# Optimization experiments

Hardware: AMD Instinct MI355X
Metric: run time of the kernel (lower is better)

The kernel has to match this reference:

```python
"""One inference step (prompt group + sample group) of a hybrid autoregressive decoder.

Per layer (sandwich RMSNorm, parallel branches merged by learned sigmoid gates):
  u = RMSNorm(x)
  [ret q | ret k | ret v | ret gate | mla q-latent | mla kv-latent | mla rope key | mem q | 3 branch gates] = u @ w_in
  A = retention with per-head decay gamma_h = 1 - 2^(-5-h), chunkwise recurrent form, per-head RMS norm,
      swish output gate, then w_ret_o (to D_MODEL)
  B = multi-head latent attention: RMSNorm'd q / kv latents, per-head no-rope part from the latent,
      one shared rotary key, softmax over the causal past, then w_mla_o (to D_MODEL)
  C = cross-attention (4 heads) into 256 memory tokens, then w_x_o (to D_MODEL)
  h = x + RMSNorm((sig(gA)*A + sig(gB)*B + sig(gC)*C) @ w_out)
  y = h + RMSNorm(SwiGLU(RMSNorm(h)))

Inputs:
  x_prompt (BATCH, SEQ, D_MODEL), positions 0..SEQ-1
  x_sample (DEC_BATCH, DEC_SEQ, D_MODEL), positions PAST_LEN..PAST_LEN+DEC_SEQ-1
  mem_prompt (BATCH, N_MEM, D_MODEL)
  cache_ckv (DEPTH, N_POOL, PAGE_SIZE, MLA_KV_LORA)   paged normalised kv latents
  cache_kpe (DEPTH, N_POOL, PAGE_SIZE, MLA_D_ROPE)    paged rotary keys
  page_table (DEC_BATCH, PAST_LEN // PAGE_SIZE) int32
  state_ret (DEPTH, DEC_BATCH, RET_HEADS, RET_DK, RET_DV) retention state after position PAST_LEN-1
  cache_mem_k, cache_mem_v (DEPTH, DEC_BATCH, N_MEM, X_HEADS, X_HD)
  followed by the weights (leading DEPTH axis).

Returns the tuple:
  y_prompt          (BATCH, SEQ, D_MODEL)
  y_sample          (DEC_BATCH, DEC_SEQ, D_MODEL)
  new_ckv_prompt    (DEPTH, BATCH, SEQ, MLA_KV_LORA)
  new_kpe_prompt    (DEPTH, BATCH, SEQ, MLA_D_ROPE)
  new_ckv_sample    (DEPTH, DEC_BATCH, DEC_SEQ, MLA_KV_LORA)   rows for positions PAST_LEN..
  new_kpe_sample    (DEPTH, DEC_BATCH, DEC_SEQ, MLA_D_ROPE)
  new_ret_prompt    (DEPTH, BATCH, RET_HEADS, RET_DK, RET_DV)
  new_ret_sample    (DEPTH, DEC_BATCH, RET_HEADS, RET_DK, RET_DV)
  new_mem_k_prompt  (DEPTH, BATCH, N_MEM, X_HEADS, X_HD)
  new_mem_v_prompt  (DEPTH, BATCH, N_MEM, X_HEADS, X_HD)
"""
import functools
import jax, jax.numpy as jnp
from jax import lax

D_MODEL = 1024
BATCH = 8
SEQ = 2048
DEPTH = 1
DEC_BATCH = 128
DEC_SEQ = 4
PAST_LEN = 8192
PAGE_SIZE = 128

RET_HEADS = 4
RET_DK = 128
RET_DV = 256
RET_CHUNK = 128
MLA_HEADS = 8
MLA_Q_LORA = 384
MLA_KV_LORA = 256
MLA_D_NOPE = 128
MLA_D_ROPE = 64
MLA_D_V = 128
MLA_Q_BLOCK = 128
N_MEM = 256
X_HEADS = 4
X_HD = 64
N_BRANCH = 3
D_FF = -(-8 * D_MODEL // (3 * 256)) * 256
ROPE_BASE = 10000.0
RMS_EPS = 1e-6
IN_SIZES = (RET_HEADS * RET_DK, RET_HEADS * RET_DK, RET_HEADS * RET_DV, RET_HEADS * RET_DV,
            MLA_Q_LORA, MLA_KV_LORA, MLA_D_ROPE, X_HEADS * X_HD, N_BRANCH * D_MODEL)
D_IN = (2 * RET_HEADS * RET_DK + 2 * RET_HEADS * RET_DV + MLA_Q_LORA + MLA_KV_LORA
        + MLA_D_ROPE + X_HEADS * X_HD + N_BRANCH * D_MODEL)


def rms_norm(x, g):
    xf = x.astype(jnp.float32)
    y = xf * lax.rsqrt(jnp.mean(xf * xf, axis=-1, keepdims=True) + RMS_EPS)
    return (y * g.astype(jnp.float32)).astype(x.dtype)


def rope(x, pos):
    half = x.shape[-1] // 2
    inv = ROPE_BASE ** (-jnp.arange(half, dtype=jnp.float32) / half)
    ang = pos.astype(jnp.float32)[:, None] * inv[None, :]
    cos, sin = jnp.cos(ang)[:, None, :], jnp.sin(ang)[:, None, :]
    xf = x.astype(jnp.float32)
    x1, x2 = xf[..., :half], xf[..., half:]
    return jnp.concatenate([x1 * cos - x2 * sin, x1 * sin + x2 * cos], axis=-1).astype(x.dtype)


def split_cols(z):
    out, off = [], 0
    for n in IN_SIZES:
        out.append(z[..., off:off + n])
        off += n
    return out


def ret_log_gamma():
    return jnp.log1p(-jnp.exp2(-5.0 - jnp.arange(RET_HEADS, dtype=jnp.float32)))


def retention_chunk(q, k, v, s):
    L = q.shape[2]
    lg = ret_log_gamma()
    i = jnp.arange(L, dtype=jnp.float32)
    diff = i[:, None] - i[None, :]
    decay = jnp.where(diff[None] >= 0, jnp.exp(jnp.maximum(diff, 0.0)[None] * lg[:, None, None]), 0.0)
    q_dec = jnp.exp((i[None, :] + 1.0) * lg[:, None])
    k_dec = jnp.exp((L - 1.0 - i[None, :]) * lg[:, None])
    inner = jnp.einsum('bhid,bhjd->bhij', q, k) * decay
    o = (jnp.einsum('bhij,bhje->bhie', inner, v)
         + jnp.einsum('bhid,bhde->bhie', q * q_dec[None, :, :, None], s))
    s_new = (s * jnp.exp(L * lg)[None, :, None, None]
             + jnp.einsum('bhjd,bhje->bhde', k * k_dec[None, :, :, None], v))
    return o, s_new


def retention_prompt(q, k, v):
    b, S = q.shape[:2]
    nc = S // RET_CHUNK

    def to_chunks(t):
        return t.reshape(b, nc, RET_CHUNK, RET_HEADS, t.shape[-1]).transpose(1, 0, 3, 2, 4)

    def step(s, xs):
        qc, kc, vc = xs
        o, s = retention_chunk(qc, kc, vc, s)
        return s, o

    s0 = jnp.zeros((b, RET_HEADS, RET_DK, RET_DV), jnp.float32)
    s_fin, o = lax.scan(step, s0, (to_chunks(q), to_chunks(k), to_chunks(v)))
    o = o.transpose(1, 0, 3, 2, 4).reshape(b, S, RET_HEADS, RET_DV)
    return o, s_fin


def retention_sample(q, k, v, s0):
    tr = lambda t: t.transpose(0, 2, 1, 3)
    o, s = retention_chunk(tr(q), tr(k), tr(v), s0)
    return tr(o), s


def mla_prompt_attend(q_lat, q_pe, ckv, kpe):
    b, S = q_lat.shape[:2]
    nb = S // MLA_Q_BLOCK
    scale = (MLA_D_NOPE + MLA_D_ROPE) ** -0.5
    kpos = jnp.arange(S)

    def blk(xs):
        ql, qp, start = xs
        s = jnp.einsum('bqhl,bkl->bhqk', ql, ckv) + jnp.einsum('bqhr,bkr->bhqk', qp, kpe)
        qpos = start + jnp.arange(MLA_Q_BLOCK)
        mask = kpos[None, :] <= qpos[:, None]
        s = jnp.where(mask, s.astype(jnp.float32) * scale, -jnp.inf)
        p = jax.nn.softmax(s, axis=-1).astype(ckv.dtype)
        return jnp.einsum('bhqk,bkl->bqhl', p, ckv)

    def to_blocks(t):
        return t.reshape(b, nb, MLA_Q_BLOCK, *t.shape[2:]).swapaxes(0, 1)

    o = lax.map(blk, (to_blocks(q_lat), to_blocks(q_pe), jnp.arange(nb) * MLA_Q_BLOCK))
    return o.swapaxes(0, 1).reshape(b, S, MLA_HEADS, MLA_KV_LORA)


def mla_sample_attend(q_lat, q_pe, ckv_new, kpe_new, ckv_past, kpe_past):
    T = q_lat.shape[1]
    P = ckv_past.shape[1]
    scale = (MLA_D_NOPE + MLA_D_ROPE) ** -0.5
    s_past = (jnp.einsum('bqhl,bkl->bhqk', q_lat, ckv_past)
              + jnp.einsum('bqhr,bkr->bhqk', q_pe, kpe_past)).astype(jnp.float32) * scale
    s_new = (jnp.einsum('bqhl,bkl->bhqk', q_lat, ckv_new)
             + jnp.einsum('bqhr,bkr->bhqk', q_pe, kpe_new)).astype(jnp.float32) * scale
    causal = jnp.arange(T)[None, :] <= jnp.arange(T)[:, None]
    s_new = jnp.where(causal, s_new, -jnp.inf)
    p = jax.nn.softmax(jnp.concatenate([s_past, s_new], axis=-1), axis=-1)
    p_past = p[..., :P].astype(ckv_past.dtype)
    p_new = p[..., P:].astype(ckv_new.dtype)
    return (jnp.einsum('bhqk,bkl->bqhl', p_past, ckv_past)
            + jnp.einsum('bhqk,bkl->bqhl', p_new, ckv_new))


def mem_kv(mem, p):
    b, m, _ = mem.shape
    mn = rms_norm(mem, p['norm_mem'])
    k = (mn @ p['w_mem_k']).reshape(b, m, X_HEADS, X_HD)
    v = (mn @ p['w_mem_v']).reshape(b, m, X_HEADS, X_HD)
    return k, v


def mem_attend(q, mk, mv):
    s = jnp.einsum('bshd,bmhd->bhsm', q, mk).astype(jnp.float32) * (X_HD ** -0.5)
    p = jax.nn.softmax(s, axis=-1).astype(mv.dtype)
    return jnp.einsum('bhsm,bmhd->bshd', p, mv)


def decoder_layer(x, pos, mem_k, mem_v, p, ret_fn, mla_fn):
    b, s, _ = x.shape
    u = rms_norm(x, p['norm_mix_pre'])
    rq, rk, rv, rg, cq, ckv, kpe, xq, gates = split_cols(u @ p['w_in'])

    rq = rope(rq.reshape(b, s, RET_HEADS, RET_DK), pos).astype(jnp.float32)
    rk = rope(rk.reshape(b, s, RET_HEADS, RET_DK), pos).astype(jnp.float32) * (RET_DK ** -0.5)
    rv = rv.reshape(b, s, RET_HEADS, RET_DV).astype(jnp.float32)
    o_ret, ret_state = ret_fn(rq, rk, rv)
    o_ret = o_ret * lax.rsqrt(jnp.mean(o_ret * o_ret, axis=-1, keepdims=True) + RMS_EPS)
    o_ret = (jax.nn.silu(rg.astype(jnp.float32)) * o_ret.reshape(b, s, RET_HEADS * RET_DV)).astype(x.dtype)
    a_ret = o_ret @ p['w_ret_o']

    cq = rms_norm(cq, p['norm_q_lat'])
    q = (cq @ p['w_uq']).reshape(b, s, MLA_HEADS, MLA_D_NOPE + MLA_D_ROPE)
    q_nope, q_pe = q[..., :MLA_D_NOPE], rope(q[..., MLA_D_NOPE:], pos)
    q_lat = jnp.einsum('bshd,hld->bshl', q_nope, p['w_uk'])
    ckv = rms_norm(ckv, p['norm_kv_lat'])
    kpe = rope(kpe[:, :, None, :], pos)[:, :, 0, :]
    o_lat = mla_fn(q_lat, q_pe, ckv, kpe)
    o_mla = jnp.einsum('bshl,hld->bshd', o_lat, p['w_uv']).reshape(b, s, MLA_HEADS * MLA_D_V)
    a_mla = o_mla @ p['w_mla_o']

    o_x = mem_attend(xq.reshape(b, s, X_HEADS, X_HD), mem_k, mem_v).reshape(b, s, X_HEADS * X_HD)
    a_x = o_x @ p['w_x_o']

    g = jax.nn.sigmoid(gates.astype(jnp.float32)).reshape(b, s, N_BRANCH, D_MODEL)
    mixed = (g[:, :, 0] * a_ret + g[:, :, 1] * a_mla + g[:, :, 2] * a_x).astype(x.dtype)
    h = x + rms_norm(mixed @ p['w_out'], p['norm_mix_post'])
    f = rms_norm(h, p['norm_ffn_pre'])
    f = (jax.nn.silu(f @ p['w_ffn_gate']) * (f @ p['w_ffn_up'])) @ p['w_ffn_down']
    y = h + rms_norm(f, p['norm_ffn_post'])
    return y, ret_state, ckv, kpe


def setup_inputs(seed: int = 0) -> dict:
    key = jax.random.key(seed)
    ks = jax.random.split(key, 32)
    n_pages = PAST_LEN // PAGE_SIZE
    n_used = DEC_BATCH * n_pages
    n_pool = n_used + max(1, n_used // 4)

    def nrm(i, shape, scale=1.0):
        return jax.random.normal(ks[i], shape, jnp.float32) * scale

    def gain(i, n):
        return 1.0 + nrm(i, (DEPTH, n), 0.05)

    page_table = jax.random.permutation(ks[5], n_pool)[:n_used].reshape(DEC_BATCH, n_pages).astype(jnp.int32)
    return {
        'x_prompt': nrm(0, (BATCH, SEQ, D_MODEL)),
        'x_sample': nrm(1, (DEC_BATCH, DEC_SEQ, D_MODEL)),
        'mem_prompt': nrm(2, (BATCH, N_MEM, D_MODEL)),
        'cache_ckv': nrm(3, (DEPTH, n_pool, PAGE_SIZE, MLA_KV_LORA)),
        'cache_kpe': nrm(4, (DEPTH, n_pool, PAGE_SIZE, MLA_D_ROPE)),
        'page_table': page_table,
        'state_ret': nrm(6, (DEPTH, DEC_BATCH, RET_HEADS, RET_DK, RET_DV), 0.5),
        'cache_mem_k': nrm(7, (DEPTH, DEC_BATCH, N_MEM, X_HEADS, X_HD)),
        'cache_mem_v': nrm(8, (DEPTH, DEC_BATCH, N_MEM, X_HEADS, X_HD)),
        'norm_mix_pre': gain(9, D_MODEL),
        'norm_mix_post': gain(10, D_MODEL),
        'norm_ffn_pre': gain(11, D_MODEL),
        'norm_ffn_post': gain(12, D_MODEL),
        'norm_mem': gain(13, D_MODEL),
        'norm_q_lat': gain(14, MLA_Q_LORA),
        'norm_kv_lat': gain(15, MLA_KV_LORA),
        'w_in': nrm(16, (DEPTH, D_MODEL, D_IN), D_MODEL ** -0.5),
        'w_uq': nrm(17, (DEPTH, MLA_Q_LORA, MLA_HEADS * (MLA_D_NOPE + MLA_D_ROPE)), MLA_Q_LORA ** -0.5),
        'w_uk': nrm(18, (DEPTH, MLA_HEADS, MLA_KV_LORA, MLA_D_NOPE), MLA_KV_LORA ** -0.5),
        'w_uv': nrm(19, (DEPTH, MLA_HEADS, MLA_KV_LORA, MLA_D_V), MLA_KV_LORA ** -0.5),
        'w_mem_k': nrm(20, (DEPTH, D_MODEL, X_HEADS * X_HD), D_MODEL ** -0.5),
        'w_mem_v': nrm(21, (DEPTH, D_MODEL, X_HEADS * X_HD), D_MODEL ** -0.5),
        'w_ret_o': nrm(22, (DEPTH, RET_HEADS * RET_DV, D_MODEL), (RET_HEADS * RET_DV) ** -0.5),
        'w_mla_o': nrm(23, (DEPTH, MLA_HEADS * MLA_D_V, D_MODEL), (MLA_HEADS * MLA_D_V) ** -0.5),
        'w_x_o': nrm(24, (DEPTH, X_HEADS * X_HD, D_MODEL), (X_HEADS * X_HD) ** -0.5),
        'w_out': nrm(25, (DEPTH, D_MODEL, D_MODEL), D_MODEL ** -0.5),
        'w_ffn_gate': nrm(26, (DEPTH, D_MODEL, D_FF), D_MODEL ** -0.5),
        'w_ffn_up': nrm(27, (DEPTH, D_MODEL, D_FF), D_MODEL ** -0.5),
        'w_ffn_down': nrm(28, (DEPTH, D_FF, D_MODEL), D_FF ** -0.5),
    }


def reference(x_prompt, x_sample, mem_prompt, cache_ckv, cache_kpe, page_table, state_ret,
              cache_mem_k, cache_mem_v, norm_mix_pre, norm_mix_post, norm_ffn_pre, norm_ffn_post,
              norm_mem, norm_q_lat, norm_kv_lat, w_in, w_uq, w_uk, w_uv, w_mem_k, w_mem_v,
              w_ret_o, w_mla_o, w_x_o, w_out, w_ffn_gate, w_ffn_up, w_ffn_down):
    db = x_sample.shape[0]
    past_len = page_table.shape[1] * cache_ckv.shape[2]
    pos_p = jnp.arange(x_prompt.shape[1])
    pos_s = past_len + jnp.arange(x_sample.shape[1])

    y_prompt, y_sample = x_prompt, x_sample
    ckv_p_l, kpe_p_l, ckv_s_l, kpe_s_l = [], [], [], []
    ret_p_l, ret_s_l, mk_p_l, mv_p_l = [], [], [], []
    for l in range(DEPTH):
        p = dict(norm_mix_pre=norm_mix_pre[l], norm_mix_post=norm_mix_post[l],
                 norm_ffn_pre=norm_ffn_pre[l], norm_ffn_post=norm_ffn_post[l],
                 norm_mem=norm_mem[l], norm_q_lat=norm_q_lat[l], norm_kv_lat=norm_kv_lat[l],
                 w_in=w_in[l], w_uq=w_uq[l], w_uk=w_uk[l], w_uv=w_uv[l],
                 w_mem_k=w_mem_k[l], w_mem_v=w_mem_v[l], w_ret_o=w_ret_o[l],
                 w_mla_o=w_mla_o[l], w_x_o=w_x_o[l], w_out=w_out[l],
                 w_ffn_gate=w_ffn_gate[l], w_ffn_up=w_ffn_up[l], w_ffn_down=w_ffn_down[l])

        mk_p, mv_p = mem_kv(mem_prompt, p)
        y_prompt, ret_p, ckv_p, kpe_p = decoder_layer(
            y_prompt, pos_p, mk_p, mv_p, p, retention_prompt, mla_prompt_attend)

        ckv_past = cache_ckv[l][page_table].reshape(db, past_len, MLA_KV_LORA)
        kpe_past = cache_kpe[l][page_table].reshape(db, past_len, MLA_D_ROPE)
        ret_fn = functools.partial(retention_sample, s0=state_ret[l].astype(jnp.float32))
        mla_fn = functools.partial(mla_sample_attend, ckv_past=ckv_past, kpe_past=kpe_past)
        y_sample, ret_s, ckv_s, kpe_s = decoder_layer(
            y_sample, pos_s, cache_mem_k[l], cache_mem_v[l], p, ret_fn, mla_fn)

        ckv_p_l.append(ckv_p)
        kpe_p_l.append(kpe_p)
        ckv_s_l.append(ckv_s)
        kpe_s_l.append(kpe_s)
        ret_p_l.append(ret_p.astype(x_prompt.dtype))
        ret_s_l.append(ret_s.astype(state_ret.dtype))
        mk_p_l.append(mk_p)
        mv_p_l.append(mv_p)

    new_ckv_prompt = jnp.stack(ckv_p_l)
    new_kpe_prompt = jnp.stack(kpe_p_l)
    new_ckv_sample = jnp.stack(ckv_s_l)
    new_kpe_sample = jnp.stack(kpe_s_l)
    new_ret_prompt = jnp.stack(ret_p_l)
    new_ret_sample = jnp.stack(ret_s_l)
    new_mem_k_prompt = jnp.stack(mk_p_l)
    new_mem_v_prompt = jnp.stack(mv_p_l)
    return (y_prompt, y_sample, new_ckv_prompt, new_kpe_prompt, new_ckv_sample, new_kpe_sample,
            new_ret_prompt, new_ret_sample, new_mem_k_prompt, new_mem_v_prompt)
```

## Files before the change

### kernel.hip

```cpp
#include <hip/hip_runtime.h>
#include <cstdio>
#include <cstdint>

#ifndef PROBE_DUP
#define PROBE_DUP -1
#endif
#ifndef PROBE_REP
#define PROBE_REP 4
#endif
#ifndef PROBE_SUB
#define PROBE_SUB 0xff
#endif
#ifndef MK_ONE_LAUNCH
#define MK_ONE_LAUNCH 1
#endif

#define LAS __attribute__((address_space(3)))
#define GAS __attribute__((address_space(1)))
#define DI __device__ __forceinline__
typedef float f32x4 __attribute__((ext_vector_type(4)));
typedef __bf16 bf16x2_t __attribute__((ext_vector_type(2)));
typedef float f32x2_t __attribute__((ext_vector_type(2)));
DI unsigned cvtpk(float lo, float hi) { f32x2_t v = {lo, hi}; bf16x2_t b = __builtin_convertvector(v, bf16x2_t); return __builtin_bit_cast(unsigned, b); }

namespace {
constexpr int DM = 1024, NB = 8, SEQ = 2048, NP = NB * SEQ, DB = 128, DS = 4, NS = DB * DS, NT = NP + NS;
constexpr int PAST = 8192, PAGE = 128, NPAGES = PAST / PAGE;
constexpr int RH = 4, RDK = 128, RDV = 256;
constexpr int MH = 8, QL = 384, KVL = 256, DNOPE = 128, DROPE = 64, DVH = 128, DQH = DNOPE + DROPE;
constexpr int NMEM = 256, XH = 4, XHD = 64;
constexpr int DFF = 2816, DIN = 7104, ZLD = 7168;
constexpr int C_RQ = 0, C_RK = 512, C_RV = 1024, C_RG = 2048, C_CQ = 3072, C_CKV = 3456, C_KPE = 3712, C_XQ = 3776, C_G = 4032;
constexpr float EPS = 1e-6f;
constexpr int NPOS = SEQ + DS;
constexpr int NTHREADS = 512, NWAVES = 8;
constexpr int LDS_BYTES = 147456;
constexpr int MISC_OFF = 147456 - 256;

constexpr size_t O_YP = 0, O_YS = O_YP + (size_t)NP * DM, O_CKVP = O_YS + (size_t)NS * DM, O_KPEP = O_CKVP + (size_t)NP * KVL,
                 O_CKVS = O_KPEP + (size_t)NP * DROPE, O_KPES = O_CKVS + (size_t)NS * KVL, O_RETP = O_KPES + (size_t)NS * DROPE,
                 O_RETS = O_RETP + (size_t)NB * RH * RDK * RDV, O_MKP = O_RETS + (size_t)DB * RH * RDK * RDV, O_MVP = O_MKP + (size_t)NB * NMEM * 256,
                 O_END = O_MVP + (size_t)NB * NMEM * 256;

constexpr size_t al256(size_t x) { return (x + 255) & ~(size_t)255; }
constexpr size_t WS_CTL = 0, CTL_BYTES = 1u << 20;
constexpr size_t WS_COSA = WS_CTL + CTL_BYTES;
constexpr size_t WS_SINA = WS_COSA + al256((size_t)NPOS * 64 * 4);
constexpr size_t WS_COSB = WS_SINA + al256((size_t)NPOS * 64 * 4);
constexpr size_t WS_SINB = WS_COSB + al256((size_t)NPOS * 32 * 4);
constexpr size_t WS_U = WS_SINB + al256((size_t)NPOS * 32 * 4);
constexpr size_t WS_MN = WS_U + (size_t)NT * DM * 4;
constexpr size_t WS_Z = WS_MN + (size_t)NB * NMEM * DM * 4;
constexpr size_t WS_RQ = WS_Z + (size_t)NT * ZLD * 4;
constexpr size_t WS_RK = WS_RQ + (size_t)NT * 512 * 4;
constexpr size_t WS_CQN = WS_RK + (size_t)NT * 512 * 4;
constexpr size_t WS_CKVN = WS_CQN + (size_t)NT * QL * 4;
constexpr size_t WS_KPER = WS_CKVN + (size_t)NT * KVL * 4;
constexpr size_t WS_Q = WS_KPER + (size_t)NT * DROPE * 4;
constexpr size_t WS_QLAT = WS_Q + (size_t)NT * 1536 * 4;
constexpr size_t WS_QPE = WS_QLAT + (size_t)NT * 2048 * 4;
constexpr size_t WS_ORET = WS_QPE + (size_t)NT * 512 * 4;
constexpr size_t WS_OLAT = WS_ORET + (size_t)NT * 1024 * 4;
constexpr size_t WS_OX = WS_OLAT + (size_t)NT * 2048 * 4;
constexpr size_t WS_OMLA = WS_OX + (size_t)NT * 256 * 4;
constexpr size_t WS_ORETN = WS_OMLA + (size_t)NT * 1024 * 4;
constexpr size_t WS_ARET = WS_ORETN + (size_t)NT * 1024 * 4;
constexpr size_t WS_AMLA = WS_ARET + (size_t)NT * 1024 * 4;
constexpr size_t WS_AX = WS_AMLA + (size_t)NT * 1024 * 4;
constexpr size_t WS_MIX = WS_AX + (size_t)NT * 1024 * 4;
constexpr size_t WS_HP = WS_MIX + (size_t)NT * 1024 * 4;
constexpr size_t WS_H = WS_HP + (size_t)NT * 1024 * 4;
constexpr size_t WS_F = WS_H + (size_t)NT * 1024 * 4;
constexpr size_t WS_GG = WS_F + (size_t)NT * 1024 * 4;
constexpr size_t WS_UP = WS_GG + (size_t)NT * DFF * 4;
constexpr size_t WS_ACT = WS_UP + (size_t)NT * DFF * 4;
constexpr size_t WS_FO = WS_ACT + (size_t)NT * DFF * 4;
constexpr size_t WS_F32_END = WS_FO + (size_t)NT * 1024 * 4;
constexpr size_t WS_WIN_T = al256(WS_F32_END);
constexpr size_t WS_WMKV_T = WS_WIN_T + (size_t)ZLD * 1024 * 2;
constexpr size_t WS_WUQ_T = WS_WMKV_T + (size_t)512 * 1024 * 2;
constexpr size_t WS_WRO_T = WS_WUQ_T + (size_t)1536 * 384 * 2;
constexpr size_t WS_WMO_T = WS_WRO_T + (size_t)1024 * 1024 * 2;
constexpr size_t WS_WXO_T = WS_WMO_T + (size_t)1024 * 1024 * 2;
constexpr size_t WS_WO_T = WS_WXO_T + (size_t)1024 * 256 * 2;
constexpr size_t WS_WGU_T = WS_WO_T + (size_t)1024 * 1024 * 2;
constexpr size_t WS_WD_T = WS_WGU_T + (size_t)5632 * 1024 * 2;
constexpr size_t WS_UB = WS_WD_T + (size_t)1024 * 2816 * 2;
constexpr size_t WS_MNB = WS_UB + (size_t)NT * 1024 * 2;
constexpr size_t WS_CQNB = WS_MNB + (size_t)2048 * 1024 * 2;
constexpr size_t WS_ORETNB = WS_CQNB + (size_t)NT * 384 * 2;
constexpr size_t WS_OMLAB = WS_ORETNB + (size_t)NT * 1024 * 2;
constexpr size_t WS_OXB = WS_OMLAB + (size_t)NT * 1024 * 2;
constexpr size_t WS_MIXB = WS_OXB + (size_t)NT * 256 * 2;
constexpr size_t WS_FB = WS_MIXB + (size_t)NT * 1024 * 2;
constexpr size_t WS_ACTB = WS_FB + (size_t)NT * 1024 * 2;
constexpr size_t WS_WUK_T = WS_ACTB + (size_t)NT * 2816 * 2;
constexpr size_t WS_WUV_T = WS_WUK_T + (size_t)1024 * 256 * 2;
constexpr size_t WS_CKVNB = WS_WUV_T + (size_t)1024 * 256 * 2;
constexpr size_t WS_KPERB = WS_CKVNB + (size_t)NT * 256 * 2;
constexpr size_t WS_XQB = WS_KPERB + (size_t)NT * 64 * 2;
constexpr size_t WS_MKB = WS_XQB + (size_t)NT * 256 * 2;
constexpr size_t WS_MVT = WS_MKB + (size_t)2048 * 256 * 2;
constexpr size_t WS_KN = WS_MVT + (size_t)2048 * 256 * 2;
constexpr size_t WS_VT = WS_KN + (size_t)NP * 1024 * 2;
constexpr size_t WS_QB = WS_VT + (size_t)NP * 1024 * 2;
constexpr size_t WS_RQT = WS_QB + (size_t)NT * 1536 * 2;
constexpr size_t WS_RKT = WS_RQT + (size_t)NP * 512 * 2;
constexpr size_t WS_RKTT = WS_RKT + (size_t)NP * 512 * 2;
constexpr size_t WS_RVT = WS_RKTT + (size_t)NP * 512 * 2;
constexpr size_t WS_UT = WS_RVT + (size_t)NT * 1024 * 2;
constexpr size_t WS_SPT = WS_UT + (size_t)512 * 32768 * 4;
constexpr size_t WS_QLATB = WS_SPT + (size_t)512 * 32768 * 2;
constexpr size_t WS_PO = WS_QLATB + (size_t)NS * 2048 * 2;
constexpr size_t WS_PML = WS_PO + (size_t)DB * 2 * 32 * 256 * 4;
constexpr size_t WS_PART = al256(WS_PML + (size_t)DB * 2 * 32 * 2 * 4);
constexpr size_t WS_QPEB_ = WS_PART + (size_t)11 * 512 * 1024 * 4;
constexpr size_t WS_QPEB = al256(WS_QPEB_ + 0 * WS_PML + (size_t)DB * 2 * 32 * 2 * 4);
constexpr size_t WS_SGB = WS_QPEB + (size_t)NT * 512 * 2;
constexpr size_t WS_SRGB = WS_SGB + (size_t)NT * 3072 * 2;
constexpr size_t WS_T0B = WS_SRGB + (size_t)NT * 1024 * 2;
constexpr size_t WS_T1B = WS_T0B + (size_t)NT * 1024 * 2;
constexpr size_t WS_WUKB = WS_T1B + (size_t)NT * 1024 * 2;
constexpr size_t WS_END = WS_WUKB + (size_t)8 * 256 * 128 * 2;

static_assert(WS_OMLAB == WS_ORETNB + (size_t)NT * 1024 * 2 && WS_OXB == WS_OMLAB + (size_t)NT * 1024 * 2 && WS_MIXB == WS_OXB + (size_t)NT * 256 * 2, "CATb = [o_ret_n | o_mla | o_x] rows of 2304");
static_assert(WS_WMO_T == WS_WRO_T + (size_t)1024 * 1024 * 2 && WS_WXO_T == WS_WMO_T + (size_t)1024 * 1024 * 2 && WS_WO_T == WS_WXO_T + (size_t)1024 * 256 * 2, "WcatT = [w_ret_o | w_mla_o | w_x_o]^T rows of 2304");
constexpr int CATLD = 2304;
constexpr int CW_BAR = 4096;

#define XB_TMO      128
#define XB_XCNT(j)  (256  + 64 * (j))
#define XB_XSUB(j)  (1280 + 64 * (j))
#define XB_XGEN(j)  (2304 + 64 * (j))
#define XB_TOP      3328
#define XB_TOPGEN   3392
#define XCD_BAR_WORDS 3456
#define XB_SPIN_CAP (1u << 25)

DI unsigned xb_ld(unsigned* p)              { return __hip_atomic_load(p, __ATOMIC_RELAXED, __HIP_MEMORY_SCOPE_AGENT); }
DI unsigned xb_add(unsigned* p, unsigned v) { return __hip_atomic_fetch_add(p, v, __ATOMIC_RELAXED, __HIP_MEMORY_SCOPE_AGENT); }
DI unsigned xb_xcc_id() { return (unsigned)__builtin_amdgcn_s_getreg((3 << 11) | 20) & 0xFu; }
#define XB_SPIN(cond, bar) do { unsigned _sp = 0; while (cond) { __builtin_amdgcn_s_sleep(1); \
    if ((++_sp & 255u) == 0u) { if (xb_ld(&(bar)[XB_TMO])) break; if (_sp > XB_SPIN_CAP) { atomicAdd(&(bar)[XB_TMO], 1u); break; } } } } while (0)

struct XcdBarrier { unsigned* bar; unsigned x; volatile LAS unsigned* st; };

DI XcdBarrier xcd_barrier_post(unsigned* bar, volatile LAS unsigned* st) {
    XcdBarrier b; b.bar = bar; b.x = xb_xcc_id(); b.st = st;
    if (threadIdx.x == 0) (void)xb_add(&bar[XB_XCNT(b.x)], 1u);
    return b;
}
DI void xcd_barrier_complete(unsigned* bar, unsigned x, unsigned& nloc, unsigned& nx) {
    const unsigned G = gridDim.x * gridDim.y * gridDim.z;
    unsigned sum, cnt, mine, sp = 0u;
    for (;;) {
        sum = 0u; cnt = 0u; mine = 0u;
#pragma unroll
        for (unsigned j = 0; j < 16; ++j) { const unsigned c = xb_ld(&bar[XB_XCNT(j)]); sum += c; cnt += (c > 0u) ? 1u : 0u; mine = (j == x) ? c : mine; }
        if (sum == G) break;
        __builtin_amdgcn_s_sleep(1);
        if ((++sp & 255u) == 0u) { if (xb_ld(&bar[XB_TMO])) break; if (sp > XB_SPIN_CAP) { atomicAdd(&bar[XB_TMO], 1u); break; } }
    }
    nloc = mine > 0u ? mine : 1u; nx = cnt > 0u ? cnt : 1u;
}
DI void xcd_barrier(const XcdBarrier& b) {
    asm volatile("s_waitcnt vmcnt(0)" ::: "memory");
    __syncthreads();
    if (threadIdx.x == 0) {
        unsigned* bar = b.bar;
        __builtin_amdgcn_s_waitcnt(0);
        unsigned nloc = b.st[0], nx = b.st[1];
        if (nloc == 0u) { xcd_barrier_complete(bar, b.x, nloc, nx); b.st[0] = nloc; b.st[1] = nx; }
        const unsigned old = xb_add(&bar[XB_XSUB(b.x)], 1u);
        const unsigned gen = old / nloc;
        if (old + 1u == (gen + 1u) * nloc) {
            __builtin_amdgcn_fence(__ATOMIC_RELEASE, "agent");
            asm volatile("s_waitcnt vmcnt(0)" ::: "memory");
            const unsigned og = xb_add(&bar[XB_TOP], 1u);
            const unsigned tg = og / nx;
            if (og + 1u == (tg + 1u) * nx) xb_add(&bar[XB_TOPGEN], 1u);
            else XB_SPIN(xb_ld(&bar[XB_TOPGEN]) == tg, bar);
            __builtin_amdgcn_fence(__ATOMIC_ACQUIRE, "agent");
            xb_add(&bar[XB_XGEN(b.x)], 1u);
            asm volatile("s_waitcnt vmcnt(0)" ::: "memory");
        } else {
            XB_SPIN(xb_ld(&bar[XB_XGEN(b.x)]) == gen, bar);
            __builtin_amdgcn_fence(__ATOMIC_ACQUIRE, "agent");
            asm volatile("s_waitcnt vmcnt(0)" ::: "memory");
        }
    }
    __syncthreads();
}

DI float wave_sum(float v) {
#pragma unroll
    for (int o = 1; o < 64; o <<= 1) v += __shfl_xor(v, o);
    return v;
}
DI float wave_max(float v) {
#pragma unroll
    for (int o = 1; o < 64; o <<= 1) v = fmaxf(v, __shfl_xor(v, o));
    return v;
}
DI float sigmoidf_(float x) { return 1.f / (1.f + expf(-x)); }
DI float siluf_(float x) { return x / (1.f + expf(-x)); }
DI f32x4 bf4_to_f32(unsigned lo, unsigned hi) { return (f32x4){__builtin_bit_cast(float, lo << 16), __builtin_bit_cast(float, lo & 0xffff0000u), __builtin_bit_cast(float, hi << 16), __builtin_bit_cast(float, hi & 0xffff0000u)}; }
DI int pos_index(int row) { return row < NP ? (row & (SEQ - 1)) : SEQ + ((row - NP) & (DS - 1)); }
DI float lg_gamma(int h) { return h == 0 ? -0.03174869831458027f : h == 1 ? -0.015748356968139112f : h == 2 ? -0.007843177461025892f : -0.003913899321136329f; }


namespace pg8 {
typedef unsigned short bf16_t;
typedef short bf16x8 __attribute__((ext_vector_type(8)));
typedef unsigned u32x4 __attribute__((ext_vector_type(4)));
typedef unsigned u32x2 __attribute__((ext_vector_type(2)));
constexpr int BM = 256, BK = 64, HALF = 128, HTB = HALF * BK * 2, STAGE_BYTES = 8 * HTB, NXCD = 8, WGM = 8;
__host__ __device__ __forceinline__ int lds_byte(int r, int c) { const int st = (r >> 4) * 2 + (c >> 5), rr = r & 15, cc = c & 31, ob = rr * 64 + cc * 2; return st * 1024 + (ob ^ (((ob >> 9) & 1) << 5)); }
__host__ __device__ __forceinline__ void stage_rc(int b, int& R, int& C) { const int st = b / 1024, sb = b % 1024, swz = sb ^ (((sb >> 9) & 1) << 5); R = (st >> 1) * 16 + swz / 64; C = (st & 1) * 32 + (swz % 64) / 2; }
__host__ __device__ __forceinline__ int perm32(int rho) { const int n = rho >> 4, i = rho & 15; return 8 * (i >> 2) + 4 * n + (i & 3); }
struct Unit { int pm, pn, ks; };
struct Gemm { const bf16_t* A; const bf16_t* Bt; int M, N, K, lda, ldb, ksl; };
struct StaticOrder {
    int nM, nN, nwg, G, c;
    __host__ __device__ void init(int M, int N, int G_, int c_) { nM = M / BM; nN = N / BM; nwg = nM * nN; G = G_; c = c_; }
    __host__ __device__ bool next(int i, Unit& u) const {
        const long L = (long)i * G + c; if (L >= nwg) return false;
        int wgid = (int)L; { const int q = nwg / NXCD, r = nwg % NXCD, xcd = wgid % NXCD, off = wgid / NXCD; wgid = (xcd < r ? xcd * (q + 1) : r * (q + 1) + (xcd - r) * q) + off; }
        const int nig = WGM * nN, gid = wgid / nig, fm = gid * WGM, gsz = (nM - fm) < WGM ? (nM - fm) : WGM;
        u.pm = fm + ((wgid % nig) % gsz); u.pn = (wgid % nig) / gsz; u.ks = 0; return true;
    }
    __device__ __forceinline__ void a_ready(const Unit&) const {}
    __device__ __forceinline__ void done(const Unit&) const {}
};
__device__ __forceinline__ unsigned cvt_pk_bf16(float lo, float hi) { return cvtpk(lo, hi); }
struct SplitOrder {
    int KS, c;
    __host__ __device__ bool next(int i, Unit& u) const { if (i != 0 || c >= 8 * KS) return false; const int tile = c / KS; u.ks = c % KS; u.pm = 64 + (tile >> 2); u.pn = tile & 3; return true; }
    __device__ __forceinline__ void a_ready(const Unit&) const {}
    __device__ __forceinline__ void done(const Unit&) const {}
};
struct EpiPart {
    static constexpr bool PERM = false, AFTER_DRAIN = false, HAS_MID = false;
    float* C;
    __device__ __forceinline__ void operator()(const f32x4 (&acc)[2][2][4][2], const Unit& u, int wr, int wc, int fr, int fq) const {
        const int row0 = (u.pm - 64) * BM + wr * 64 + fr, col0 = u.pn * BM + wc * 32 + 4 * fq; float* base = C + (size_t)u.ks * (512 * 1024);
#pragma unroll
        for (int ai = 0; ai < 2; ++ai)
#pragma unroll
            for (int m = 0; m < 4; ++m) { float* rowp = base + (size_t)(row0 + ai * HALF + m * 16) * 1024 + col0;
#pragma unroll
                for (int bj = 0; bj < 2; ++bj)
#pragma unroll
                    for (int n = 0; n < 2; ++n) *(f32x4*)(rowp + bj * HALF + n * 16) = acc[ai][bj][m][n]; }
    }
};
struct P1Order {
    StaticOrder so;
    __host__ __device__ void init(int G_, int c_) { so.init(64 * 256, 24 * 256, G_, c_); }
    __host__ __device__ bool next(int i, Unit& u) const {
        const long L = (long)i * so.G + so.c;
        if (L < 1536) { so.next(i, u); if (u.pn >= 4) u.pn += 4; return true; }
        u.ks = 0;
        if (L < 1536 + 56) { const int idx = (int)L - 1536; u.pm = 64 + idx / 28; u.pn = idx % 28; return true; }
        if (L < 1536 + 56 + 16) { const int idx = (int)L - 1592; u.pm = 66 + idx / 2; u.pn = 28 + idx % 2; return true; }
        return false;
    }
    __device__ __forceinline__ void a_ready(const Unit&) const {}
    __device__ __forceinline__ void done(const Unit&) const {}
};
struct EpiP1 {
    static constexpr bool PERM = true, AFTER_DRAIN = false, HAS_MID = false;
    bf16_t* Zp; int ldz; float* mk; float* mv; bf16_t* srg; bf16_t* sg; int c_rg, c_g;
    __device__ __forceinline__ void operator()(const f32x4 (&acc)[2][2][4][2], const Unit& u, int wr, int wc, int fr, int fq) const {
        if (u.pm >= 66) {
            float* base = (u.pn == 28) ? mk : mv; const int row0 = (u.pm - 66) * BM + wr * 64 + fr, col0 = wc * 32 + 8 * fq;
#pragma unroll
            for (int ai = 0; ai < 2; ++ai)
#pragma unroll
                for (int m = 0; m < 4; ++m) { float* rowp = base + (size_t)(row0 + ai * HALF + m * 16) * 256 + col0;
#pragma unroll
                    for (int bj = 0; bj < 2; ++bj) { *(f32x4*)(rowp + bj * HALF) = acc[ai][bj][m][0]; *(f32x4*)(rowp + bj * HALF + 4) = acc[ai][bj][m][1]; } }
            return;
        }
        const int row0 = u.pm * BM + wr * 64 + fr, col0 = u.pn * BM + wc * 32 + 8 * fq;
#pragma unroll
        for (int bj = 0; bj < 2; ++bj) { const int c = col0 + bj * HALF;
            if (c >= c_g + 3072) continue;
            const int kind = c >= c_g ? 2 : (c >= c_rg && c < c_rg + 1024) ? 1 : 0;
            bf16_t* dst = kind == 2 ? sg + (c - c_g) : kind == 1 ? srg + (c - c_rg) : Zp + c; const int ld = kind == 2 ? 3072 : kind == 1 ? 1024 : ldz;
#pragma unroll
            for (int ai = 0; ai < 2; ++ai)
#pragma unroll
                for (int m = 0; m < 4; ++m) { f32x4 v0 = acc[ai][bj][m][0], v1 = acc[ai][bj][m][1];
                    if (kind) {
#pragma unroll
                        for (int e = 0; e < 4; ++e) { const float s0 = __builtin_amdgcn_rcpf(1.f + __expf(-v0[e])), s1 = __builtin_amdgcn_rcpf(1.f + __expf(-v1[e]));        v0[e] = kind == 2 ? s0 : v0[e] * s0; v1[e] = kind == 2 ? s1 : v1[e] * s1; } }
                    u32x4 w; w.x = cvt_pk_bf16(v0[0], v0[1]); w.y = cvt_pk_bf16(v0[2], v0[3]); w.z = cvt_pk_bf16(v1[0], v1[1]); w.w = cvt_pk_bf16(v1[2], v1[3]);
                    *(u32x4*)(dst + (size_t)(row0 + ai * HALF + m * 16) * ld) = w; } }
    }
};
struct EpiF32S {
    static constexpr bool PERM = false, AFTER_DRAIN = false, HAS_MID = false;
    float* C; int ldc; int split_tiles; size_t split_stride;
    __device__ __forceinline__ void operator()(const f32x4 (&acc)[2][2][4][2], const Unit& u, int wr, int wc, int fr, int fq) const {
        int pn = u.pn; float* base = C; if (split_tiles) { const int t = pn / split_tiles; base += (size_t)t * split_stride; pn -= t * split_tiles; }
        const int row0 = u.pm * BM + wr * 64 + fr, col0 = pn * BM + wc * 32 + 4 * fq;
#pragma unroll
        for (int ai = 0; ai < 2; ++ai)
#pragma unroll
            for (int m = 0; m < 4; ++m) { float* rowp = base + (size_t)(row0 + ai * HALF + m * 16) * ldc + col0;
#pragma unroll
                for (int bj = 0; bj < 2; ++bj)
#pragma unroll
                    for (int n = 0; n < 2; ++n) *(f32x4*)(rowp + bj * HALF + n * 16) = acc[ai][bj][m][n]; }
    }
};
struct EpiBf16S {
    static constexpr bool PERM = true, AFTER_DRAIN = false, HAS_MID = false;
    bf16_t* O; int ldc;
    __device__ __forceinline__ void operator()(const f32x4 (&acc)[2][2][4][2], const Unit& u, int wr, int wc, int fr, int fq) const {
        const int row0 = u.pm * BM + wr * 64 + fr, col0 = u.pn * BM + wc * 32 + 8 * fq;
#pragma unroll
        for (int ai = 0; ai < 2; ++ai)
#pragma unroll
            for (int m = 0; m < 4; ++m) { bf16_t* rowp = O + (size_t)(row0 + ai * HALF + m * 16) * ldc + col0;
#pragma unroll
                for (int bj = 0; bj < 2; ++bj) { const f32x4 v0 = acc[ai][bj][m][0], v1 = acc[ai][bj][m][1];
                    u32x4 w; w.x = cvt_pk_bf16(v0[0], v0[1]); w.y = cvt_pk_bf16(v0[2], v0[3]); w.z = cvt_pk_bf16(v1[0], v1[1]); w.w = cvt_pk_bf16(v1[2], v1[3]);
                    *(u32x4*)(rowp + bj * HALF) = w; } }
    }
};
struct EpiSwiGLU {
    static constexpr bool PERM = true, AFTER_DRAIN = false, HAS_MID = false;
    bf16_t* O; int ldc;
    __device__ __forceinline__ void operator()(const f32x4 (&acc)[2][2][4][2], const Unit& u, int wr, int wc, int fr, int fq) const {
        const int row0 = u.pm * BM + wr * 64 + fr, col0 = u.pn * (BM / 2) + wc * 16 + 4 * fq;
#pragma unroll
        for (int ai = 0; ai < 2; ++ai)
#pragma unroll
            for (int m = 0; m < 4; ++m) { bf16_t* rowp = O + (size_t)(row0 + ai * HALF + m * 16) * ldc + col0;
#pragma unroll
                for (int bj = 0; bj < 2; ++bj) { const f32x4 v0 = acc[ai][bj][m][0], v1 = acc[ai][bj][m][1];
                    const float a0 = v0[0] * __builtin_amdgcn_rcpf(1.f + __expf(-v0[0])) * v0[1], a1 = v0[2] * __builtin_amdgcn_rcpf(1.f + __expf(-v0[2])) * v0[3];
                    const float a2 = v1[0] * __builtin_amdgcn_rcpf(1.f + __expf(-v1[0])) * v1[1], a3 = v1[2] * __builtin_amdgcn_rcpf(1.f + __expf(-v1[2])) * v1[3];
                    u32x2 w; w.x = cvt_pk_bf16(a0, a1); w.y = cvt_pk_bf16(a2, a3);
                    *(u32x2*)(rowp + bj * (HALF / 2)) = w; } }
    }
};
template <int MODE  > struct EpiGate {
    static constexpr bool PERM = true, AFTER_DRAIN = false, HAS_MID = false;
    const bf16_t* sg; const bf16_t* tin; bf16_t* tout; int ldc;
    __device__ __forceinline__ void operator()(const f32x4 (&acc)[2][2][4][2], const Unit& u, int wr, int wc, int fr, int fq) const {
        const int row0 = u.pm * BM + wr * 64 + fr, col0 = u.pn * BM + wc * 32 + 8 * fq;
#pragma unroll
        for (int ai = 0; ai < 2; ++ai)
#pragma unroll
            for (int m = 0; m < 4; ++m) { const size_t r = (size_t)(row0 + ai * HALF + m * 16);
#pragma unroll
                for (int bj = 0; bj < 2; ++bj) { const int c = col0 + bj * HALF;
                    const u32x4 gq = *(const u32x4*)(sg + r * 3072 + c); u32x4 tq = {0u, 0u, 0u, 0u}; if (MODE >= 1) tq = *(const u32x4*)(tin + r * ldc + c);
                    const f32x4 v0 = acc[ai][bj][m][0], v1 = acc[ai][bj][m][1]; u32x4 w;
#define EG_ONE(dst, x0, x1, gw_, tw_) { float a_ = (x0) * __builtin_bit_cast(float, (gw_) << 16), b_ = (x1) * __builtin_bit_cast(float, (gw_) & 0xffff0000u); \
                        if (MODE >= 1) { a_ += __builtin_bit_cast(float, (tw_) << 16); b_ += __builtin_bit_cast(float, (tw_) & 0xffff0000u); } dst = cvt_pk_bf16(a_, b_); }
                    EG_ONE(w.x, v0[0], v0[1], gq.x, tq.x) EG_ONE(w.y, v0[2], v0[3], gq.y, tq.y) EG_ONE(w.z, v1[0], v1[1], gq.z, tq.z) EG_ONE(w.w, v1[2], v1[3], gq.w, tq.w)
#undef EG_ONE
                    *(u32x4*)(tout + r * ldc + c) = w; } }
    }
};
struct EpiGate3 {
    static constexpr bool PERM = true, AFTER_DRAIN = false, HAS_MID = true;
    const bf16_t* sg; bf16_t* out; int ldc; int t1, t2;
    __device__ __forceinline__ void mid(f32x4 (&acc)[2][2][4][2], const Unit& u, int wr, int wc, int fr, int fq, int seam) const {
        int row0 = u.pm * BM + wr * 64 + fr, col0 = u.pn * BM + wc * 32 + 8 * fq;
        asm volatile("" : "+v"(row0), "+v"(col0));
#pragma unroll
        for (int ai = 0; ai < 2; ++ai)
#pragma unroll
            for (int m = 0; m < 4; ++m) { const bf16_t* gp = sg + (size_t)(row0 + ai * HALF + m * 16) * 3072 + seam * 1024 + col0;
#pragma unroll
                for (int bj = 0; bj < 2; ++bj) { const u32x4 ga = *(const u32x4*)(gp + bj * HALF), gb = *(const u32x4*)(gp + 1024 + bj * HALF);
#define EG3_R(a_, b_, hi_) (fmaxf(__builtin_bit_cast(float, (hi_) ? ((a_) & 0xffff0000u) : ((a_) << 16)), 1e-30f) * __builtin_amdgcn_rcpf(fmaxf(__builtin_bit_cast(float, (hi_) ? ((b_) & 0xffff0000u) : ((b_) << 16)), 1e-30f)))
                    acc[ai][bj][m][0][0] *= EG3_R(ga.x, gb.x, 0); acc[ai][bj][m][0][1] *= EG3_R(ga.x, gb.x, 1); acc[ai][bj][m][0][2] *= EG3_R(ga.y, gb.y, 0); acc[ai][bj][m][0][3] *= EG3_R(ga.y, gb.y, 1);
                    acc[ai][bj][m][1][0] *= EG3_R(ga.z, gb.z, 0); acc[ai][bj][m][1][1] *= EG3_R(ga.z, gb.z, 1); acc[ai][bj][m][1][2] *= EG3_R(ga.w, gb.w, 0); acc[ai][bj][m][1][3] *= EG3_R(ga.w, gb.w, 1);
#undef EG3_R
                } }
    }
    __device__ __forceinline__ void operator()(const f32x4 (&acc)[2][2][4][2], const Unit& u, int wr, int wc, int fr, int fq) const {
        const int row0 = u.pm * BM + wr * 64 + fr, col0 = u.pn * BM + wc * 32 + 8 * fq;
#pragma unroll
        for (int ai = 0; ai < 2; ++ai)
#pragma unroll
            for (int m = 0; m < 4; ++m) { const size_t r = (size_t)(row0 + ai * HALF + m * 16);
#pragma unroll
                for (int bj = 0; bj < 2; ++bj) { const int c = col0 + bj * HALF;
                    const u32x4 gq = *(const u32x4*)(sg + r * 3072 + 2048 + c); const f32x4 v0 = acc[ai][bj][m][0], v1 = acc[ai][bj][m][1]; u32x4 w;
#define EG3_G(g_, hi_) fmaxf(__builtin_bit_cast(float, (hi_) ? ((g_) & 0xffff0000u) : ((g_) << 16)), 1e-30f)
                    w.x = cvt_pk_bf16(v0[0] * EG3_G(gq.x, 0), v0[1] * EG3_G(gq.x, 1)); w.y = cvt_pk_bf16(v0[2] * EG3_G(gq.y, 0), v0[3] * EG3_G(gq.y, 1));
                    w.z = cvt_pk_bf16(v1[0] * EG3_G(gq.z, 0), v1[1] * EG3_G(gq.z, 1)); w.w = cvt_pk_bf16(v1[2] * EG3_G(gq.w, 0), v1[3] * EG3_G(gq.w, 1));
#undef EG3_G
                    *(u32x4*)(out + r * ldc + c) = w; } }
    }
};
template <class Epi, class Sched, bool ALIGN_EPI = false, bool SP2 = false>
__device__ __forceinline__ void gemm_phase(LAS unsigned char* lds, const Gemm g, const Sched& S, const Epi& E) {
    int tid_ = threadIdx.x; asm volatile("" : "+v"(tid_));
    const int tid = tid_, wid = __builtin_amdgcn_readfirstlane(tid >> 6), lane = tid & 63, wr = wid >> 2, wc = wid & 3, fr = lane & 15, fq = lane >> 4;
    const int K = g.K, nt = K / BK;
    unsigned voffA[2], voffB[2];
#pragma unroll
    for (int i = 0; i < 2; ++i) { int R, C; stage_rc(tid * 16 + i * 8192, R, C); const int Rb = Epi::PERM ? ((R & ~31) + perm32(R & 31)) : R;
        voffA[i] = (unsigned)(R * g.lda + C) * 2u; voffB[i] = (unsigned)(Rb * g.ldb + C) * 2u; }
    const size_t kstep = (size_t)(BK * 2);
    const size_t hstepA = (size_t)HALF * g.lda * 2, hstepB = (size_t)HALF * g.ldb * 2;
    const size_t tstepA = 2 * hstepA, tstepB = 2 * hstepB;
    const unsigned ldsw = (unsigned)wid * 1024u;
    const int aoff = lds_byte(wr * 64 + fr, fq * 8), boff = lds_byte(wc * 32 + fr, fq * 8);
#define PG8_SA(b, h) (((b) * 2 + (h)) * HTB)
#define PG8_SB(b, h) ((4 + (b) * 2 + (h)) * HTB)
#define PG8_STAGE(bufoff, gbase, voff) do { _Pragma("unroll") for (int _i = 0; _i < 2; ++_i) \
        __builtin_amdgcn_global_load_lds((const unsigned*)((const char*)(gbase) + (voff)[_i]), (LAS unsigned*)(lds + (bufoff) + ldsw + _i * 8192), 16, 0, 0); } while (0)
#define PG8_LDA(dst, b, h) do { _Pragma("unroll") for (int m = 0; m < 4; ++m) _Pragma("unroll") for (int k = 0; k < 2; ++k) dst[m][k] = *(const LAS bf16x8*)(lds + PG8_SA(b, h) + aoff + m * 2048 + k * 1024); } while (0)
#define PG8_LDB(dst, b, h) do { _Pragma("unroll") for (int n = 0; n < 2; ++n) _Pragma("unroll") for (int k = 0; k < 2; ++k) dst[n][k] = *(const LAS bf16x8*)(lds + PG8_SB(b, h) + boff + n * 2048 + k * 1024); } while (0)
#define PG8_MMA(ai, bj, At, Bt) do { __builtin_amdgcn_s_setprio(1); _Pragma("unroll") for (int m = 0; m < 4; ++m) _Pragma("unroll") for (int n = 0; n < 2; ++n) _Pragma("unroll") for (int k = 0; k < 2; ++k) \
        acc[ai][bj][m][n] = __builtin_amdgcn_mfma_f32_16x16x32_bf16(Bt[n][k], At[m][k], acc[ai][bj][m][n], 0, 0, 0); __builtin_amdgcn_s_setprio(0); } while (0)
#define PG8_WAIT_V(n) asm volatile("s_waitcnt vmcnt(" #n ")" ::: "memory")
#define PG8_WAIT_L(n) asm volatile("s_waitcnt lgkmcnt(" #n ")" ::: "memory")
#define PG8_BAR __builtin_amdgcn_s_barrier()
#define PG8_SCHED __builtin_amdgcn_sched_barrier(0)
    Unit cur, nxt; int ui = 0;
    if (!S.next(0, cur)) return;
    f32x4 acc[2][2][4][2];
#pragma unroll
    for (int a = 0; a < 2; ++a)
#pragma unroll
        for (int b = 0; b < 2; ++b)
#pragma unroll
            for (int m = 0; m < 4; ++m)
#pragma unroll
                for (int n = 0; n < 2; ++n) acc[a][b][m][n] = (f32x4){0.f, 0.f, 0.f, 0.f};
    bf16x8 At[4][2], B0[2][2], B1[2][2];
    const size_t kslb = (size_t)g.ksl * 2;
    const char* cA = (const char*)g.A + (size_t)cur.pm * tstepA + cur.ks * kslb; const char* cB = (const char*)g.Bt + (size_t)cur.pn * tstepB + cur.ks * kslb;
    S.a_ready(cur);
    if constexpr (SP2) {
        PG8_STAGE(PG8_SB(0, 0), cB, voffB); PG8_STAGE(PG8_SB(0, 1), cB + hstepB, voffB); PG8_STAGE(PG8_SA(0, 0), cA, voffA); PG8_STAGE(PG8_SA(0, 1), cA + hstepA, voffA);
        if (wr == 1) PG8_BAR;
        PG8_WAIT_V(2); PG8_BAR;
        PG8_STAGE(PG8_SB(1, 0), cB + kstep, voffB); PG8_STAGE(PG8_SA(1, 0), cA + kstep, voffA); PG8_STAGE(PG8_SB(1, 1), cB + hstepB + kstep, voffB);
        PG8_WAIT_V(6); PG8_BAR;
    } else {
        PG8_STAGE(PG8_SB(0, 0), cB, voffB); PG8_STAGE(PG8_SA(0, 0), cA, voffA); PG8_STAGE(PG8_SB(0, 1), cB + hstepB, voffB); PG8_STAGE(PG8_SA(0, 1), cA + hstepA, voffA);
        if (wr == 1) PG8_BAR;
        PG8_WAIT_V(4); PG8_BAR;
        PG8_STAGE(PG8_SB(1, 0), cB + kstep, voffB); PG8_STAGE(PG8_SA(1, 0), cA + kstep, voffA); PG8_STAGE(PG8_SB(1, 1), cB + hstepB + kstep, voffB);
        PG8_WAIT_V(6); PG8_BAR;
    }
    for (;;) {
        const bool has_next = S.next(ui + 1, nxt);
        const char* nA = has_next ? (const char*)g.A + (size_t)nxt.pm * tstepA + nxt.ks * kslb : cA; const char* nB = has_next ? (const char*)g.Bt + (size_t)nxt.pn * tstepB + nxt.ks * kslb : cB;
#pragma unroll 1
        for (int t = 0; t < nt; t += 2) {
            const bool last = (t == nt - 2);
            const char* a1 = cA + (size_t)(t + 1) * kstep;
            const char* a2 = last ? nA : cA + (size_t)(t + 2) * kstep; const char* b2 = last ? nB : cB + (size_t)(t + 2) * kstep;
            const char* a3 = a2 + kstep; const char* b3 = b2 + kstep;
            if (last && has_next) S.a_ready(nxt);
            if constexpr (Epi::HAS_MID) { if (t == E.t1 || t == E.t2) E.mid(acc, cur, wr, wc, fr, fq, t == E.t1 ? 0 : 1); }
            if constexpr (SP2) {
            PG8_LDB(B0, 0, 0); PG8_LDB(B1, 0, 1); PG8_SCHED; PG8_LDA(At, 0, 0); PG8_STAGE(PG8_SA(1, 1), a1 + hstepA, voffA);
            PG8_WAIT_V(8); PG8_WAIT_L(0); PG8_BAR; PG8_MMA(0, 0, At, B0); PG8_MMA(0, 1, At, B1); PG8_BAR; PG8_SCHED;
            PG8_LDA(At, 0, 1); PG8_STAGE(PG8_SB(0, 0), b2, voffB); PG8_STAGE(PG8_SB(0, 1), b2 + hstepB, voffB); PG8_STAGE(PG8_SA(0, 0), a2, voffA);
            PG8_WAIT_V(8); PG8_WAIT_L(0); PG8_BAR; PG8_MMA(1, 0, At, B0); PG8_MMA(1, 1, At, B1); PG8_BAR; PG8_SCHED;
            PG8_LDB(B0, 1, 0); PG8_LDB(B1, 1, 1); PG8_SCHED; PG8_LDA(At, 1, 0); PG8_STAGE(PG8_SA(0, 1), a2 + hstepA, voffA);
            PG8_WAIT_V(8); PG8_WAIT_L(0); PG8_BAR; PG8_MMA(0, 0, At, B0); PG8_MMA(0, 1, At, B1); PG8_BAR; PG8_SCHED;
            PG8_LDA(At, 1, 1); PG8_STAGE(PG8_SB(1, 0), b3, voffB); PG8_STAGE(PG8_SB(1, 1), b3 + hstepB, voffB); PG8_STAGE(PG8_SA(1, 0), a3, voffA);
            PG8_WAIT_V(8); PG8_WAIT_L(0); PG8_BAR; PG8_MMA(1, 0, At, B0); PG8_MMA(1, 1, At, B1); PG8_BAR; PG8_SCHED;
            } else {
            PG8_LDB(B0, 0, 0); PG8_SCHED; PG8_LDA(At, 0, 0); PG8_STAGE(PG8_SA(1, 1), a1 + hstepA, voffA);
            PG8_WAIT_L(8); PG8_BAR; PG8_WAIT_L(0); PG8_MMA(0, 0, At, B0); PG8_BAR; PG8_SCHED;
            PG8_LDB(B1, 0, 1); PG8_STAGE(PG8_SB(0, 0), b2, voffB);
            PG8_BAR; PG8_WAIT_L(0); PG8_MMA(0, 1, At, B1); PG8_BAR;
            PG8_LDA(At, 0, 1); PG8_STAGE(PG8_SA(0, 0), a2, voffA);
            PG8_BAR; PG8_WAIT_L(0); PG8_MMA(1, 0, At, B0); PG8_BAR; PG8_SCHED;
            PG8_STAGE(PG8_SB(0, 1), b2 + hstepB, voffB);
            PG8_WAIT_V(6); PG8_BAR; PG8_MMA(1, 1, At, B1); PG8_BAR;
            PG8_LDB(B0, 1, 0); PG8_SCHED; PG8_LDA(At, 1, 0); PG8_STAGE(PG8_SA(0, 1), a2 + hstepA, voffA);
            PG8_WAIT_L(8); PG8_BAR; PG8_WAIT_L(0); PG8_MMA(0, 0, At, B0); PG8_BAR; PG8_SCHED;
            PG8_LDB(B1, 1, 1); PG8_STAGE(PG8_SB(1, 0), b3, voffB);
            PG8_BAR; PG8_WAIT_L(0); PG8_MMA(0, 1, At, B1); PG8_BAR;
            PG8_LDA(At, 1, 1); PG8_STAGE(PG8_SA(1, 0), a3, voffA);
            PG8_BAR; PG8_WAIT_L(0); PG8_MMA(1, 0, At, B0); PG8_BAR; PG8_SCHED;
            PG8_STAGE(PG8_SB(1, 1), b3 + hstepB, voffB);
            PG8_WAIT_V(6); PG8_BAR; PG8_MMA(1, 1, At, B1); PG8_BAR;
            }
        }
        if constexpr (ALIGN_EPI) { if (wr == 0) PG8_BAR; }
        if constexpr (!Epi::AFTER_DRAIN) { E(acc, cur, wr, wc, fr, fq); S.done(cur); }
        if (!has_next) break;
#pragma unroll
        for (int a = 0; a < 2; ++a)
#pragma unroll
            for (int b = 0; b < 2; ++b)
#pragma unroll
                for (int m = 0; m < 4; ++m)
#pragma unroll
                    for (int n = 0; n < 2; ++n) acc[a][b][m][n] = (f32x4){0.f, 0.f, 0.f, 0.f};
        cur = nxt; cA = nA; cB = nB; ++ui;
        if constexpr (ALIGN_EPI) { if (wr == 1) PG8_BAR; }
    }
    PG8_WAIT_V(0);
    if constexpr (!ALIGN_EPI) { if (wr == 0) PG8_BAR; }
    PG8_BAR;
    if constexpr (Epi::AFTER_DRAIN) { E.fused(acc, cur, wr, wc, fr, fq, lds, wid, lane); S.done(cur); }
#undef PG8_SA
#undef PG8_SB
#undef PG8_STAGE
#undef PG8_LDA
#undef PG8_LDB
#undef PG8_MMA
#undef PG8_WAIT_V
#undef PG8_WAIT_L
#undef PG8_BAR
#undef PG8_SCHED
}
}
typedef unsigned short bf16_t;
DI unsigned pk2(float lo, float hi) { return pg8::cvt_pk_bf16(lo, hi); }
DI bf16_t f2bf(float f) { return (bf16_t)(pg8::cvt_pk_bf16(f, 0.f) & 0xffffu); }
DI void transpose_item(const float* W, int N, bf16_t* WT, int ldt, int row_off, int rmul, LAS float* scr, int item, int lane) {
    const int nblk = N / 32, kb = item / nblk, nb = item % nblk, k0 = 64 * kb, n0 = 32 * nb;
#pragma unroll 8
    for (int i = 0; i < 32; ++i) { const int kk = 2 * i + (lane >> 5); scr[kk * 33 + (lane & 31)] = W[(size_t)(k0 + kk) * N + n0 + (lane & 31)]; }
    asm volatile("s_waitcnt lgkmcnt(0)" ::: "memory");
    const int c = lane & 7;
#pragma unroll
    for (int j = 0; j < 4; ++j) { const int n = (lane >> 3) + 8 * j; const LAS float* sp = scr + (8 * c) * 33 + n;
        pg8::u32x4 o; o.x = pk2(sp[0 * 33], sp[1 * 33]); o.y = pk2(sp[2 * 33], sp[3 * 33]); o.z = pk2(sp[4 * 33], sp[5 * 33]); o.w = pk2(sp[6 * 33], sp[7 * 33]);
        *(pg8::u32x4*)(WT + (size_t)(row_off + rmul * (n0 + n)) * ldt + k0 + 8 * c) = o; }
    asm volatile("s_waitcnt lgkmcnt(0)" ::: "memory");
}
DI void transpose_w(const float* W, int K, int N, bf16_t* WT, int ldt, int row_off, LAS float* scr, int gw, int NGW, int lane, int& rot, int rmul = 1) {
    const int nitems = (K / 64) * (N / 32);
    int first = gw - (rot % NGW); if (first < 0) first += NGW;
    for (int it = first; it < nitems; it += NGW) transpose_item(W, N, WT, ldt, row_off, rmul, scr, it, lane);
    rot += nitems;
}

struct Args {
    const float* in[29]; float* out; unsigned char* ws; int ph_lo, ph_hi, sub, pad;
};

DI unsigned short f2bf_raw(float f) { unsigned u = __builtin_bit_cast(unsigned, f); return (unsigned short)((u + 0x7fffu + ((u >> 16) & 1u)) >> 16); }
DI void sgemm_naive(LAS float* lds, const float* __restrict__ A, int lda, const float* __restrict__ B, long sbk, long sbn,
                    float* __restrict__ C, int ldc, int M, int N, int K, int bid, int G, unsigned short* Cb = nullptr) {
    LAS float* As = lds;
    LAS float* Bs = lds + 16 * 132;
    const int tid = threadIdx.x, tx = tid & 15, ty = tid >> 4;
    const int ntn = N / 64, ntiles = (M / 128) * ntn;
    for (int t = bid; t < ntiles; t += G) {
        const int m0 = (t / ntn) * 128, n0 = (t % ntn) * 64;
        float acc[4][4];
#pragma unroll
        for (int i = 0; i < 4; ++i)
#pragma unroll
            for (int j = 0; j < 4; ++j) acc[i][j] = 0.f;
        for (int k0 = 0; k0 < K; k0 += 16) {
            {
                const int r = tid >> 2, kq = (tid & 3) * 4;
                const float4 v = *(const float4*)(A + (size_t)(m0 + r) * lda + k0 + kq);
                As[(kq + 0) * 132 + r] = v.x; As[(kq + 1) * 132 + r] = v.y; As[(kq + 2) * 132 + r] = v.z; As[(kq + 3) * 132 + r] = v.w;
            }
#pragma unroll
            for (int i = 0; i < 2; ++i) {
                const int idx = tid + i * 512, kk = idx >> 6, nn = idx & 63;
                Bs[kk * 64 + nn] = B[(size_t)(k0 + kk) * sbk + (size_t)(n0 + nn) * sbn];
            }
            __syncthreads();
#pragma unroll
            for (int kk = 0; kk < 16; ++kk) {
                const f32x4 a = *(const LAS f32x4*)(As + kk * 132 + ty * 4);
                const f32x4 b = *(const LAS f32x4*)(Bs + kk * 64 + tx * 4);
                const float av[4] = {a.x, a.y, a.z, a.w}, bv[4] = {b.x, b.y, b.z, b.w};
#pragma unroll
                for (int i = 0; i < 4; ++i)
#pragma unroll
                    for (int j = 0; j < 4; ++j) acc[i][j] += av[i] * bv[j];
            }
            __syncthreads();
        }
#pragma unroll
        for (int i = 0; i < 4; ++i) {
            float4 o; o.x = acc[i][0]; o.y = acc[i][1]; o.z = acc[i][2]; o.w = acc[i][3];
            if (Cb) { unsigned short* cb = Cb + (size_t)(m0 + ty * 4 + i) * ldc + n0 + tx * 4; cb[0] = f2bf_raw(o.x); cb[1] = f2bf_raw(o.y); cb[2] = f2bf_raw(o.z); cb[3] = f2bf_raw(o.w); }
            else *(float4*)(C + (size_t)(m0 + ty * 4 + i) * ldc + n0 + tx * 4) = o;
        }
    }
}

template <int DQK, int DV, bool V_IN_K, int MODE, class KV, class QF>
DI void attn_naive(LAS float* lds, const KV& kv, int nk_loop, const QF& qf, bool active, int limit, float scale, float lg, int tq, float* optr) {
    constexpr int KS = DQK + 1;
    constexpr int VS = V_IN_K ? KS : DV;
    LAS float* Ks = lds;
    LAS float* Vs = V_IN_K ? Ks : (lds + 64 * KS);
    LAS float* qs = lds + 64 * KS + (V_IN_K ? 0 : 64 * DV);
    LAS float* ps = qs + 8 * DQK;
    static_assert((64 * KS + (V_IN_K ? 0 : 64 * DV) + 8 * DQK + 8 * 64) * 4 <= MISC_OFF, "attn_naive LDS");
    const int tid = threadIdx.x, lane = tid & 63, w = tid >> 6;
    __syncthreads();
    for (int d = lane; d < DQK; d += 64) qs[w * DQK + d] = active ? qf(d) : 0.f;
    float m = -INFINITY, l = 0.f;
    float acc[DV / 64];
#pragma unroll
    for (int c = 0; c < DV / 64; ++c) acc[c] = 0.f;
    for (int base = 0; base < nk_loop; base += 64) {
        __syncthreads();
        for (int idx = tid; idx < 64 * DQK; idx += NTHREADS) { const int j = idx / DQK, d = idx - j * DQK, key = base + j; Ks[j * KS + d] = key < nk_loop ? kv.k(key, d) : 0.f; }
        if (!V_IN_K) for (int idx = tid; idx < 64 * DV; idx += NTHREADS) { const int j = idx / DV, e = idx - j * DV, key = base + j; Vs[j * DV + e] = key < nk_loop ? kv.v(key, e) : 0.f; }
        __syncthreads();
        const int key = base + lane; const bool valid = active && key <= limit && key < nk_loop;
        float s = 0.f;
        for (int d = 0; d < DQK; ++d) s += qs[w * DQK + d] * Ks[lane * KS + d];
        float p;
        if (MODE == 0) {
            s *= scale;
            const float cm = wave_max(valid ? s : -INFINITY);
            const float mn = fmaxf(m, cm);
            const float alpha = (mn == -INFINITY) ? 1.f : expf(m - mn);
            p = valid ? expf(s - mn) : 0.f;
            l = l * alpha + wave_sum(p);
#pragma unroll
            for (int c = 0; c < DV / 64; ++c) acc[c] *= alpha;
            m = mn;
        } else {
            p = valid ? s * expf((float)(tq - key) * lg) : 0.f;
        }
        ps[w * 64 + lane] = p;
        __syncthreads();
        for (int j = 0; j < 64; ++j) { const float pj = ps[w * 64 + j];
#pragma unroll
            for (int c = 0; c < DV / 64; ++c) acc[c] += pj * Vs[j * VS + lane + 64 * c]; }
    }
    if (active) {
#pragma unroll
        for (int c = 0; c < DV / 64; ++c) optr[lane + 64 * c] = (MODE == 0) ? acc[c] / l : acc[c];
    }
}

struct KvMlaPrompt { const float* ckvn; const float* kper; int b;
    DI float k(int key, int d) const { const size_t row = (size_t)b * SEQ + key; return d < KVL ? ckvn[row * KVL + d] : kper[row * DROPE + (d - KVL)]; }
    DI float v(int, int) const { return 0.f; } };
struct KvMlaSample { const float* ckvn; const float* kper; const float* cckv; const float* ckpe; const int* pt; int b;
    DI float k(int key, int d) const {
        if (key < PAST) { const size_t r = (size_t)pt[b * NPAGES + (key >> 7)] * PAGE + (key & (PAGE - 1)); return d < KVL ? cckv[r * KVL + d] : ckpe[r * DROPE + (d - KVL)]; }
        const size_t row = (size_t)NP + b * DS + (key - PAST); return d < KVL ? ckvn[row * KVL + d] : kper[row * DROPE + (d - KVL)]; }
    DI float v(int, int) const { return 0.f; } };
struct KvRet { const float* rk; const float* z; int b, h;
    DI float k(int key, int d) const { return rk[((size_t)b * SEQ + key) * 512 + h * RDK + d]; }
    DI float v(int key, int e) const { return z[((size_t)b * SEQ + key) * ZLD + C_RV + h * RDV + e]; } };
struct KvMem { const float* mk; const float* mv; int b, h;
    DI float k(int key, int d) const { return mk[(((size_t)b * NMEM + key) * XH + h) * XHD + d]; }
    DI float v(int key, int e) const { return mv[(((size_t)b * NMEM + key) * XH + h) * XHD + e]; } };


typedef float f32x16 __attribute__((ext_vector_type(16)));
typedef short bf16x8 __attribute__((ext_vector_type(8)));
typedef short s16x4 __attribute__((ext_vector_type(4)));
typedef unsigned u32x4_t __attribute__((ext_vector_type(4)));
typedef unsigned u32x2_t __attribute__((ext_vector_type(2)));
DI int crow(int i, int h) { return (i & 3) + 8 * (i >> 2) + 4 * h; }
#define MFMA32(a, b, c) __builtin_amdgcn_mfma_f32_32x32x16_bf16((a), (b), (c), 0, 0, 0)
template <int DQK, int DV, bool CAUSAL, class Src>
DI void flash_unit(LAS unsigned char* lds, const Src& src, int qpos0, int ntiles, bf16_t* O, int ldo, float c2) {
    constexpr int KP = DQK + 8, VP = 68, KS = DQK / 16, NBLK = DV / 32;
    constexpr int KBYTES = 64 * KP * 2, VBYTES = DV * VP * 2, BUF = KBYTES + VBYTES;
    constexpr int D8 = DQK / 8, NPK = (64 * D8) / NTHREADS, NPV = (DV * 8) / NTHREADS;
    static_assert((64 * D8) % NTHREADS == 0 && (DV * 8) % NTHREADS == 0 && 2 * BUF <= 131072, "flash_unit geometry");
    const int tid = threadIdx.x, lane = tid & 63, w = __builtin_amdgcn_readfirstlane(tid >> 6), l31 = lane & 31, h = lane >> 5;
    bf16x8 qf[KS];
#pragma unroll
    for (int s_ = 0; s_ < KS; ++s_) qf[s_] = src.qfrag(32 * w + l31, s_, h);
    f32x16 o[NBLK];
#pragma unroll
    for (int b = 0; b < NBLK; ++b)
#pragma unroll
        for (int i = 0; i < 16; ++i) o[b][i] = 0.f;
    float m = -INFINITY, lsum = 0.f;
    u32x4_t kreg[NPK], vreg[NPV];
#define FL_LOAD(t_) do { _Pragma("unroll") for (int i_ = 0; i_ < NPK; ++i_) { const int p_ = tid + i_ * NTHREADS; kreg[i_] = src.kpiece(64 * (t_) + p_ / D8, p_ % D8); } \
                         _Pragma("unroll") for (int i_ = 0; i_ < NPV; ++i_) { const int p_ = tid + i_ * NTHREADS; vreg[i_] = src.vpiece(p_ >> 3, 64 * (t_) + 8 * (p_ & 7)); } } while (0)
#define FL_STORE(buf_) do { _Pragma("unroll") for (int i_ = 0; i_ < NPK; ++i_) { const int p_ = tid + i_ * NTHREADS; *(LAS u32x4_t*)(lds + (buf_) * BUF + ((p_ / D8) * KP + (p_ % D8) * 8) * 2) = kreg[i_]; } \
                          _Pragma("unroll") for (int i_ = 0; i_ < NPV; ++i_) { const int p_ = tid + i_ * NTHREADS; LAS unsigned char* a_ = lds + (buf_) * BUF + KBYTES + ((p_ >> 3) * VP + (p_ & 7) * 8) * 2; \
                              *(LAS u32x2_t*)a_ = (u32x2_t){vreg[i_].x, vreg[i_].y}; *(LAS u32x2_t*)(a_ + 8) = (u32x2_t){vreg[i_].z, vreg[i_].w}; } } while (0)
    __syncthreads();
    FL_LOAD(0); FL_STORE(0);
    __syncthreads();
    const int qmine = qpos0 + 32 * w + l31, qlast = qpos0 + 32 * w + 31;
    for (int t = 0; t < ntiles; ++t) {
        const int buf = t & 1;
        if (t + 1 < ntiles) FL_LOAD(t + 1);
        if (!CAUSAL || 64 * t <= qlast) {
            const LAS unsigned char* kb_ = lds + buf * BUF; const LAS unsigned char* vb_ = kb_ + KBYTES;
            f32x16 st[2];
#pragma unroll
            for (int kb = 0; kb < 2; ++kb) {
#pragma unroll
                for (int i = 0; i < 16; ++i) st[kb][i] = 0.f;
#pragma unroll
                for (int g_ = 0; g_ < KS / 4; ++g_) { bf16x8 kf[4];
#pragma unroll
                    for (int j = 0; j < 4; ++j) kf[j] = *(const LAS bf16x8*)(kb_ + ((32 * kb + l31) * KP + 16 * (4 * g_ + j) + 8 * h) * 2);
#pragma unroll
                    for (int j = 0; j < 4; ++j) st[kb] = MFMA32(kf[j], qf[4 * g_ + j], st[kb]);
                    __builtin_amdgcn_sched_barrier(0); }
            }
            if (CAUSAL && 64 * t + 63 > qpos0 + 32 * w) {
#pragma unroll
                for (int kb = 0; kb < 2; ++kb)
#pragma unroll
                    for (int i = 0; i < 16; ++i) { const int key = 64 * t + 32 * kb + crow(i, h); st[kb][i] = key <= qmine ? st[kb][i] : -INFINITY; }
            }
            float mx = -INFINITY;
#pragma unroll
            for (int kb = 0; kb < 2; ++kb)
#pragma unroll
                for (int i = 0; i < 16; ++i) mx = fmaxf(mx, st[kb][i]);
            mx = fmaxf(mx, __shfl_xor(mx, 32));
            const float mn = fmaxf(m, mx);
            { const float alpha = __builtin_amdgcn_exp2f((m - mn) * c2);
                lsum *= alpha;
#pragma unroll
                for (int b = 0; b < NBLK; ++b)
#pragma unroll
                    for (int i = 0; i < 16; ++i) o[b][i] *= alpha;
                m = mn;
            }
            const float nmc = -mn * c2;
            float ps = 0.f;
#pragma unroll
            for (int kb = 0; kb < 2; ++kb)
#pragma unroll
                for (int i = 0; i < 16; ++i) { const float p = __builtin_amdgcn_exp2f(__builtin_fmaf(st[kb][i], c2, nmc)); st[kb][i] = p; ps += p; }
            lsum += ps;
            bf16x8 pf[4];
#pragma unroll
            for (int ks = 0; ks < 4; ++ks) { const int kb = ks >> 1, s2 = ks & 1; u32x4_t pk;
                pk.x = cvtpk(st[kb][8 * s2 + 0], st[kb][8 * s2 + 1]); pk.y = cvtpk(st[kb][8 * s2 + 2], st[kb][8 * s2 + 3]);
                pk.z = cvtpk(st[kb][8 * s2 + 4], st[kb][8 * s2 + 5]); pk.w = cvtpk(st[kb][8 * s2 + 6], st[kb][8 * s2 + 7]); pf[ks] = __builtin_bit_cast(bf16x8, pk); }
            __builtin_amdgcn_sched_barrier(0);
#pragma unroll
            for (int b = 0; b < NBLK; ++b) { bf16x8 vf[4];
#pragma unroll
                for (int ks = 0; ks < 4; ++ks) { const LAS unsigned char* a_ = vb_ + ((32 * b + l31) * VP + 16 * ks + 4 * h) * 2;
                    const s16x4 lo = *(const LAS s16x4*)a_, hi = *(const LAS s16x4*)(a_ + 16);
                    vf[ks] = __builtin_shufflevector(lo, hi, 0, 1, 2, 3, 4, 5, 6, 7); }
#pragma unroll
                for (int ks = 0; ks < 4; ++ks) o[b] = MFMA32(vf[ks], pf[ks], o[b]);
                __builtin_amdgcn_sched_barrier(0); }
        }
        if (t + 1 < ntiles) FL_STORE(buf ^ 1);
        __syncthreads();
    }
#undef FL_LOAD
#undef FL_STORE
    lsum += __shfl_xor(lsum, 32);
    const float inv = 1.f / lsum;
    bf16_t* orow = O + (size_t)(32 * w + l31) * ldo;
#pragma unroll
    for (int b = 0; b < NBLK; ++b)
#pragma unroll
        for (int g = 0; g < 4; ++g) { u32x2_t pk; pk.x = cvtpk(o[b][4 * g + 0] * inv, o[b][4 * g + 1] * inv); pk.y = cvtpk(o[b][4 * g + 2] * inv, o[b][4 * g + 3] * inv);
            *(u32x2_t*)(orow + 32 * b + 8 * g + 4 * h) = pk; }
}
struct SrcMlaP { const bf16_t* kn; const bf16_t* kpe; const bf16_t* vt; const bf16_t* qraw; const bf16_t* qpe; int b, hh; size_t row0;
    DI bf16x8 qfrag(int r, int s_, int h8) const { return s_ < 8 ? *(const bf16x8*)(qraw + (row0 + r) * 1536 + hh * DQH + 16 * s_ + 8 * h8) : *(const bf16x8*)(qpe + (row0 + r) * 512 + hh * DROPE + 16 * (s_ - 8) + 8 * h8); }
    DI u32x4_t kpiece(int key, int d8) const { const size_t row = (size_t)b * SEQ + key;
        return d8 < 16 ? *(const u32x4_t*)(kn + row * 1024 + hh * DNOPE + d8 * 8) : *(const u32x4_t*)(kpe + row * DROPE + (d8 - 16) * 8); }
    DI u32x4_t vpiece(int dv, int key0) const { return *(const u32x4_t*)(vt + (size_t)(hh * DVH + dv) * NP + (size_t)b * SEQ + key0); } };
struct SrcMemP { const bf16_t* mk; const bf16_t* mvt; const bf16_t* xq; int b, hh; size_t row0;
    DI bf16x8 qfrag(int r, int s_, int h8) const { return *(const bf16x8*)(xq + (row0 + r) * ZLD + hh * XHD + 16 * s_ + 8 * h8); }
    DI u32x4_t kpiece(int key, int d8) const { return *(const u32x4_t*)(mk + ((size_t)b * NMEM + key) * 256 + hh * XHD + d8 * 8); }
    DI u32x4_t vpiece(int dv, int key0) const { return *(const u32x4_t*)(mvt + (size_t)(hh * XHD + dv) * (NB * NMEM) + (size_t)b * NMEM + key0); } };


typedef short v4i16_t __attribute__((ext_vector_type(4)));
DI s16x4 vtr(const LAS unsigned char* p) { return __builtin_bit_cast(s16x4, __builtin_amdgcn_ds_read_tr16_b64_v4i16((LAS v4i16_t*)p)); }
constexpr int MS_NSPLIT = 2, MS_KEYS = PAST / MS_NSPLIT, MS_TILES = MS_KEYS / 64;
DI void mla_sample_unit(LAS unsigned char* lds, const float* __restrict__ cckv, const float* __restrict__ ckpe, const int* __restrict__ pt,
                        const bf16_t* __restrict__ QLATb, const bf16_t* __restrict__ QPEb, float* __restrict__ PO, float* __restrict__ PML, int b, int split, float c2) {
    constexpr int KP = 328, KBYTES = 64 * KP * 2, SP = 68;
    LAS float* Sc = (LAS float*)(lds + 2 * KBYTES);
    const int tid = threadIdx.x, lane = tid & 63, w = __builtin_amdgcn_readfirstlane(tid >> 6), l31 = lane & 31, hh = lane >> 5, l15 = lane & 15, g4 = lane >> 4;
    const int kg = w >> 1, qg = w & 1;
    bf16x8 qf[10];
    { const int qi = 16 * qg + l15, t = qi >> 3, head = qi & 7;
      const bf16_t* ql = QLATb + (size_t)(b * DS + t) * 2048 + head * KVL + 8 * g4;
      const bf16_t* qp = QPEb + (size_t)(NP + b * DS + t) * 512 + head * DROPE + 8 * g4;
#pragma unroll
      for (int s_ = 0; s_ < 8; ++s_) qf[s_] = *(const bf16x8*)(ql + 32 * s_);
#pragma unroll
      for (int s_ = 0; s_ < 2; ++s_) qf[8 + s_] = *(const bf16x8*)(qp + 32 * s_); }
    f32x16 o;
#pragma unroll
    for (int i = 0; i < 16; ++i) o[i] = 0.f;
    float m = -INFINITY, lsum = 0.f;
    f32x4 crA[8], prA[2], crB[8], prB[2];
    const unsigned voffc = (unsigned)(((tid >> 6) * KVL + 4 * (tid & 63)) * 4), voffp = (unsigned)(((tid >> 4) * DROPE + 4 * (tid & 15)) * 4);
#define MS_LOAD(t_, CR_, PR_) do { const int key0_ = split * MS_KEYS + 64 * (t_); const int pg_ = __builtin_amdgcn_readfirstlane(pt[b * NPAGES + (key0_ >> 7)]); \
        const size_t rowb_ = (size_t)pg_ * PAGE + (key0_ & (PAGE - 1)); const char* cb_ = (const char*)(cckv + rowb_ * KVL); const char* pb_ = (const char*)(ckpe + rowb_ * DROPE); \
        _Pragma("unroll") for (int i_ = 0; i_ < 8; ++i_) CR_[i_] = __builtin_nontemporal_load((const f32x4*)(cb_ + (size_t)i_ * (8 * KVL * 4) + voffc)); \
        _Pragma("unroll") for (int i_ = 0; i_ < 2; ++i_) PR_[i_] = __builtin_nontemporal_load((const f32x4*)(pb_ + (size_t)i_ * (32 * DROPE * 4) + voffp)); } while (0)
#define MS_STORE(buf_, CR_, PR_) do { \
        _Pragma("unroll") for (int i_ = 0; i_ < 8; ++i_) { const int pc_ = tid + i_ * NTHREADS; *(LAS u32x2_t*)(lds + (buf_) * KBYTES + ((pc_ >> 6) * KP + 4 * (pc_ & 63)) * 2) = (u32x2_t){cvtpk(CR_[i_][0], CR_[i_][1]), cvtpk(CR_[i_][2], CR_[i_][3])}; } \
        _Pragma("unroll") for (int i_ = 0; i_ < 2; ++i_) { const int pc_ = tid + i_ * NTHREADS; *(LAS u32x2_t*)(lds + (buf_) * KBYTES + ((pc_ >> 4) * KP + KVL + 4 * (pc_ & 15)) * 2) = (u32x2_t){cvtpk(PR_[i_][0], PR_[i_][1]), cvtpk(PR_[i_][2], PR_[i_][3])}; } } while (0)
    __syncthreads();
    MS_LOAD(0, crA, prA); MS_LOAD(1, crB, prB); MS_STORE(0, crA, prA); MS_LOAD(2, crA, prA);
    __syncthreads();
    const int q4 = (lane & 15) >> 2, p4 = lane & 3, blk = (lane >> 4) & 1;
    auto tile = [&](const int buf) __attribute__((always_inline)) {
        const LAS unsigned char* kb_ = lds + buf * KBYTES;
        {   f32x4 s4 = {0.f, 0.f, 0.f, 0.f};
            const LAS unsigned char* kr_ = kb_ + ((16 * kg + l15) * KP + 8 * g4) * 2;
#pragma unroll
            for (int g_ = 0; g_ < 2; ++g_) { bf16x8 kf[5];
#pragma unroll
                for (int j = 0; j < 5; ++j) kf[j] = *(const LAS bf16x8*)(kr_ + 64 * (5 * g_ + j));
#pragma unroll
                for (int j = 0; j < 5; ++j) s4 = __builtin_amdgcn_mfma_f32_16x16x32_bf16(kf[j], qf[5 * g_ + j], s4, 0, 0, 0); }
            *(LAS f32x4*)(Sc + (16 * qg + l15) * SP + 16 * kg + 4 * g4) = s4; }
        __syncthreads();
        f32x4 sv[8];
#pragma unroll
        for (int i = 0; i < 8; ++i) sv[i] = *(const LAS f32x4*)(Sc + l31 * SP + 8 * i + 4 * hh);
        float mx = -INFINITY;
#pragma unroll
        for (int i = 0; i < 8; ++i) mx = fmaxf(mx, fmaxf(fmaxf(sv[i][0], sv[i][1]), fmaxf(sv[i][2], sv[i][3])));
        mx = fmaxf(mx, __shfl_xor(mx, 32));
        const float mn = fmaxf(m, mx);
        if (__builtin_amdgcn_ballot_w64(mn > m) != 0ull) {
            const float alpha = __builtin_amdgcn_exp2f((m - mn) * c2);
            lsum *= alpha;
#pragma unroll
            for (int i = 0; i < 16; ++i) o[i] *= alpha;
            m = mn;
        }
        const float nmc = -mn * c2;
        float ps = 0.f;
#pragma unroll
        for (int i = 0; i < 8; ++i)
#pragma unroll
            for (int e = 0; e < 4; ++e) { const float p = __builtin_amdgcn_exp2f(__builtin_fmaf(sv[i][e], c2, nmc)); sv[i][e] = p; ps += p; }
        lsum += ps;
#pragma unroll
        for (int ks = 0; ks < 4; ++ks) { const LAS unsigned char* a_ = kb_ + ((16 * ks + 4 * hh + q4) * KP + 32 * w + 16 * blk + 4 * p4) * 2;
            const s16x4 lo = vtr(a_), hi = vtr(a_ + 8 * KP * 2);
            const bf16x8 vf = __builtin_shufflevector(lo, hi, 0, 1, 2, 3, 4, 5, 6, 7); u32x4_t pk;
            pk.x = cvtpk(sv[2 * ks][0], sv[2 * ks][1]); pk.y = cvtpk(sv[2 * ks][2], sv[2 * ks][3]);
            pk.z = cvtpk(sv[2 * ks + 1][0], sv[2 * ks + 1][1]); pk.w = cvtpk(sv[2 * ks + 1][2], sv[2 * ks + 1][3]);
            o = MFMA32(vf, __builtin_bit_cast(bf16x8, pk), o); }
    };
    static_assert(MS_TILES % 2 == 0 && MS_TILES >= 4 && 2 * KBYTES + 32 * SP * 4 <= MISC_OFF, "mla_sample_unit pipeline");
#pragma unroll 1
    for (int t = 0; t < MS_TILES; t += 2) {
        tile(0);
        MS_STORE(1, crB, prB);
        if (t + 3 < MS_TILES) MS_LOAD(t + 3, crB, prB);
        __syncthreads();
        tile(1);
        if (t + 2 < MS_TILES) { MS_STORE(0, crA, prA); }
        if (t + 4 < MS_TILES) MS_LOAD(t + 4, crA, prA);
        __syncthreads();
    }
#undef MS_LOAD
#undef MS_STORE
    lsum += __shfl_xor(lsum, 32);
    const int item = b * MS_NSPLIT + split;
    if (w == 0 && lane < 32) { PML[(item * 32 + lane) * 2] = m * c2; PML[(item * 32 + lane) * 2 + 1] = lsum; }
#pragma unroll
    for (int i = 0; i < 16; ++i) PO[((size_t)item * 32 + l31) * KVL + 32 * w + crow(i, hh)] = o[i];
}


DI void ret_fused_phase(LAS unsigned char* lds, const bf16_t* __restrict__ RQt, const bf16_t* __restrict__ RKt, const bf16_t* __restrict__ RVT, bf16_t* __restrict__ ORETb, float* __restrict__ state_out, int bid, int G) {
    constexpr int PITCH = 136, KT_B = 128 * PITCH * 2, VT_B = 32 * PITCH * 2, NCH = SEQ / 128;
    int tid_ = threadIdx.x; asm volatile("" : "+v"(tid_));
    const int tid = tid_, lane = tid & 63, w = __builtin_amdgcn_readfirstlane(tid >> 6), l31 = lane & 31, hh = lane >> 5;
    const int ib = w < 4 ? 3 - (w >> 1) : (w >> 1) - 2, kh = w & 1;
    const int q4 = (lane & 15) >> 2, p4 = lane & 3, blk = (lane >> 4) & 1;
    LAS unsigned char* Kt = lds; LAS unsigned char* Vt = lds + KT_B; LAS unsigned char* SPl = Vt + VT_B; LAS float* RED = (LAS float*)(SPl + VT_B);
    static_assert(KT_B + 2 * VT_B + 4 * 16 * 64 * 4 <= MISC_OFF, "ret_fused_phase LDS");
    for (int v = bid; v < NB * RH * 8; v += G) {
        const int it = ((v & 7) * 4 + (v >> 6)) * 8 + ((v >> 3) & 7);
        const int ds = it & 7, h = (it >> 3) & 3, b = it >> 5; const float g128 = __expf(128.f * lg_gamma(h));
        f32x16 S;
#pragma unroll
        for (int i = 0; i < 16; ++i) S[i] = 0.f;
        u32x4_t kregA[4], vregA, kregB[4], vregB;
        const unsigned voffk = (unsigned)(((tid >> 4) * 512 + 8 * (tid & 15)) * 2), voffv = (unsigned)(((tid >> 4) * NT + 8 * (tid & 15)) * 2), voffq = (unsigned)((l31 * 512 + 8 * hh) * 2), voffo = (unsigned)((l31 * 1024 + 4 * hh) * 2);
#define RF_LOAD(c_, kreg, vreg) do { const size_t tok0_ = (size_t)b * SEQ + (c_) * 128; const char* kb_ = (const char*)(RKt + tok0_ * 512 + h * RDK); \
            _Pragma("unroll") for (int i_ = 0; i_ < 4; ++i_) kreg[i_] = *(const u32x4_t*)(kb_ + (size_t)i_ * (32 * 512 * 2) + voffk); \
            vreg = *(const u32x4_t*)((const char*)(RVT + (size_t)(h * RDV + 32 * ds) * NT + tok0_) + voffv); } while (0)
#define RF_LOADQ(c_, Q_) do { const char* qb_ = (const char*)(RQt + ((size_t)b * SEQ + (c_) * 128 + 32 * ib) * 512 + h * RDK + 64 * kh); _Pragma("unroll") for (int s_ = 0; s_ < 4; ++s_) Q_[s_] = *(const bf16x8*)(qb_ + 32 * s_ + voffq); } while (0)
        bf16x8 qf[4], qfnA[4], qfnB[4];
        RF_LOAD(0, kregA, vregA); RF_LOADQ(0, qfnA); RF_LOAD(1, kregB, vregB); RF_LOADQ(1, qfnB);
        __syncthreads();
        for (int i = tid; i < VT_B / 16; i += NTHREADS) *(LAS u32x4_t*)(SPl + i * 16) = (u32x4_t){0u, 0u, 0u, 0u};
        u32x2_t opk[2] = {{0u, 0u}, {0u, 0u}};
#define RF_FLUSH(c_) do { char* ob_ = (char*)(ORETb + ((size_t)b * SEQ + (c_) * 128 + 32 * ib) * 1024 + h * RDV + 32 * ds + 16 * kh); \
            *(u32x2_t*)(ob_ + voffo) = opk[0]; *(u32x2_t*)(ob_ + 16 + voffo) = opk[1]; } while (0)
        auto chunk = [&](const int c, u32x4_t (&kreg)[4], u32x4_t& vreg, bf16x8 (&qfn)[4]) __attribute__((always_inline)) {
#pragma unroll
            for (int i = 0; i < 4; ++i) { const int p = tid + i * NTHREADS; *(LAS u32x4_t*)(Kt + ((p >> 4) * PITCH + 8 * (p & 15)) * 2) = kreg[i]; }
            *(LAS u32x4_t*)(Vt + ((tid >> 4) * PITCH + 8 * (tid & 15)) * 2) = vreg;
#pragma unroll
            for (int s_ = 0; s_ < 4; ++s_) qf[s_] = qfn[s_];
            __syncthreads();
            RF_FLUSH(c > 0 ? c - 1 : 0);
            { const int cn = c + 2 < NCH ? c + 2 : NCH - 1; RF_LOAD(cn, kreg, vreg); RF_LOADQ(cn, qfn); }
            f32x16 o;
#pragma unroll
            for (int i = 0; i < 16; ++i) o[i] = 0.f;
#pragma unroll 1
            for (int jb = 0; jb <= ib; ++jb) {
                f32x16 x;
#pragma unroll
                for (int i = 0; i < 16; ++i) x[i] = 0.f;
#pragma unroll
                for (int s_ = 0; s_ < 4; ++s_) { const bf16x8 kf = *(const LAS bf16x8*)(Kt + ((32 * jb + l31) * PITCH + 64 * kh + 16 * s_ + 8 * hh) * 2); x = MFMA32(kf, qf[s_], x); }
                if (jb == ib) {
#pragma unroll
                    for (int i = 0; i < 16; ++i) x[i] = (crow(i, hh) <= l31) ? x[i] : 0.f;
                }
#pragma unroll
                for (int s2 = 0; s2 < 2; ++s2) {
                    u32x4_t pk; pk.x = cvtpk(x[8 * s2 + 0], x[8 * s2 + 1]); pk.y = cvtpk(x[8 * s2 + 2], x[8 * s2 + 3]); pk.z = cvtpk(x[8 * s2 + 4], x[8 * s2 + 5]); pk.w = cvtpk(x[8 * s2 + 6], x[8 * s2 + 7]);
                    const LAS unsigned char* vp = Vt + (l31 * PITCH + 32 * jb + 16 * s2 + 4 * hh) * 2;
                    const s16x4 lo = *(const LAS s16x4*)vp, hi = *(const LAS s16x4*)(vp + 16);
                    o = MFMA32(__builtin_shufflevector(lo, hi, 0, 1, 2, 3, 4, 5, 6, 7), __builtin_bit_cast(bf16x8, pk), o); }
            }
#pragma unroll
            for (int s_ = 0; s_ < 4; ++s_) { const bf16x8 sf = *(const LAS bf16x8*)(SPl + (l31 * PITCH + 64 * kh + 16 * s_ + 8 * hh) * 2); o = MFMA32(sf, qf[s_], o); }
#pragma unroll
            for (int i = 0; i < 8; ++i) RED[((ib * 2 + kh) * 8 + i) * 64 + lane] = kh ? o[i] : o[8 + i];
            if (w < 4) {
                f32x16 u;
#pragma unroll
                for (int i = 0; i < 16; ++i) u[i] = 0.f;
#pragma unroll
                for (int s_ = 0; s_ < 8; ++s_) { const LAS unsigned char* a_ = Kt + ((16 * s_ + 4 * hh + q4) * PITCH + 32 * w + 16 * blk + 4 * p4) * 2;
                    const s16x4 alo = vtr(a_), ahi = vtr(a_ + 8 * PITCH * 2);
                    const LAS unsigned char* vp = Vt + (l31 * PITCH + 16 * s_ + 4 * hh) * 2;
                    const s16x4 blo = *(const LAS s16x4*)vp, bhi = *(const LAS s16x4*)(vp + 16);
                    u = MFMA32(__builtin_shufflevector(alo, ahi, 0, 1, 2, 3, 4, 5, 6, 7), __builtin_shufflevector(blo, bhi, 0, 1, 2, 3, 4, 5, 6, 7), u); }
#pragma unroll
                for (int i = 0; i < 16; ++i) S[i] = S[i] * g128 + u[i];
            }
            __syncthreads();
#pragma unroll
            for (int g = 0; g < 2; ++g) { const LAS float* rp = RED + ((ib * 2 + (kh ^ 1)) * 8 + 4 * g) * 64 + lane;
                const float o0 = (kh ? o[8 + 4 * g + 0] : o[4 * g + 0]) + rp[0], o1 = (kh ? o[8 + 4 * g + 1] : o[4 * g + 1]) + rp[64], o2 = (kh ? o[8 + 4 * g + 2] : o[4 * g + 2]) + rp[128], o3 = (kh ? o[8 + 4 * g + 3] : o[4 * g + 3]) + rp[192];
                opk[g] = (u32x2_t){cvtpk(o0, o1), cvtpk(o2, o3)}; }
            if (w < 4) {
#pragma unroll
                for (int g = 0; g < 4; ++g) *(LAS u32x2_t*)(SPl + (l31 * PITCH + 32 * w + 8 * g + 4 * hh) * 2) = (u32x2_t){cvtpk(S[4 * g + 0] * g128, S[4 * g + 1] * g128), cvtpk(S[4 * g + 2] * g128, S[4 * g + 3] * g128)};
            }
                };
        static_assert(NCH % 2 == 0, "chunk pairs");
#pragma unroll 1
        for (int c = 0; c < NCH; c += 2) { chunk(c, kregA, vregA, qfnA); chunk(c + 1, kregB, vregB, qfnB); }
        RF_FLUSH(NCH - 1);
#undef RF_LOAD
#undef RF_LOADQ
#undef RF_FLUSH
        if (w < 4) {
            float* so = state_out + ((size_t)(b * RH + h) * RDK + 32 * w) * RDV + 32 * ds + l31;
#pragma unroll
            for (int i = 0; i < 16; ++i) so[(size_t)crow(i, hh) * RDV] = S[i];
        }
    }
}

struct QPtr { const float* p; DI float operator()(int d) const { return p[d]; } };
struct QMla { const float* ql; const float* qp; DI float operator()(int d) const { return d < KVL ? ql[d] : qp[d - KVL]; } };
DI void rms_row(const float* x, const float* g, float* o, int n, int lane) {
    float s = 0.f;
    for (int i = lane; i < n; i += 64) { const float v = x[i]; s += v * v; }
    const float r = rsqrtf(wave_sum(s) / (float)n + EPS);
    for (int i = lane; i < n; i += 64) o[i] = x[i] * r * g[i];
}

DI void rms_row_bf16(const float* x, const float* g, bf16_t* o, int n, int lane) {
    float s = 0.f;
    for (int i = lane; i < n; i += 64) { const float v = x[i]; s += v * v; }
    const float r = rsqrtf(wave_sum(s) / (float)n + EPS);
    for (int i = lane; i < n; i += 64) o[i] = f2bf(x[i] * r * g[i]);
}
#define GEMM_PHASE(EPI, ...) pg8::gemm_phase<EPI, pg8::StaticOrder, true, true>(__VA_ARGS__)
#define GEMM_SPLIT(...) pg8::gemm_phase<pg8::EpiPart, pg8::SplitOrder, true, true>(__VA_ARGS__)
__global__ void __launch_bounds__(NTHREADS, 2) fwd_kernel(Args args) {
    extern __shared__ __attribute__((aligned(16))) unsigned char lds_raw[];
    LAS unsigned char* ldsb = (LAS unsigned char*)lds_raw;
    LAS float* lds = (LAS float*)ldsb;
    volatile LAS unsigned* MISC = (volatile LAS unsigned*)(ldsb + MISC_OFF);
    const int tid = threadIdx.x, lane = tid & 63, wave = tid >> 6;
    const int G = gridDim.x, bid = blockIdx.x;
    const int gw = bid * NWAVES + wave, NGW = G * NWAVES;
    unsigned char* ws = args.ws;
    float* out = args.out;
    const int lo = args.ph_lo, hi = args.ph_hi;

    if (tid < 64) MISC[tid] = 0u;
    __syncthreads();
    XcdBarrier bar; bar.bar = (unsigned*)(ws + WS_CTL) + CW_BAR; bar.x = 0; bar.st = MISC;
    if (hi - lo > 1) bar = xcd_barrier_post((unsigned*)(ws + WS_CTL) + CW_BAR, MISC);
#define IN(k) (lo <= (k) && (k) < hi)
#define PHASE_IDS int tid_l_ = threadIdx.x; asm volatile("" : "+v"(tid_l_)); const int tid = tid_l_, lane = tid & 63, wave = tid >> 6, gw = bid * NWAVES + wave; (void)tid; (void)lane; (void)wave; (void)gw;
#define SEAM(k) do { if (IN(k) && IN((k) + 1)) xcd_barrier(bar); } while (0)

#define x_prompt ((const float*)(args.in[0]))
#define x_sample ((const float*)(args.in[1]))
#define mem_prompt ((const float*)(args.in[2]))
#define cache_ckv ((const float*)(args.in[3]))
#define cache_kpe ((const float*)(args.in[4]))
#define page_table ((const int*)args.in[5])
#define state_ret ((const float*)(args.in[6]))
#define cache_mem_k ((const float*)(args.in[7]))
#define cache_mem_v ((const float*)(args.in[8]))
#define g_mix_pre ((const float*)(args.in[9]))
#define g_mix_post ((const float*)(args.in[10]))
#define g_ffn_pre ((const float*)(args.in[11]))
#define g_ffn_post ((const float*)(args.in[12]))
#define g_mem ((const float*)(args.in[13]))
#define g_qlat ((const float*)(args.in[14]))
#define g_kvlat ((const float*)(args.in[15]))
#define w_in ((const float*)(args.in[16]))
#define w_uq ((const float*)(args.in[17]))
#define w_uk ((const float*)(args.in[18]))
#define w_uv ((const float*)(args.in[19]))
#define w_mem_k ((const float*)(args.in[20]))
#define w_mem_v ((const float*)(args.in[21]))
#define w_ret_o ((const float*)(args.in[22]))
#define w_mla_o ((const float*)(args.in[23]))
#define w_x_o ((const float*)(args.in[24]))
#define w_out ((const float*)(args.in[25]))
#define w_gate ((const float*)(args.in[26]))
#define w_up ((const float*)(args.in[27]))
#define w_down ((const float*)(args.in[28]))
#define COSA ((float*)(ws + WS_COSA))
#define SINA ((float*)(ws + WS_SINA))
#define COSB ((float*)(ws + WS_COSB))
#define SINB ((float*)(ws + WS_SINB))
#define U ((float*)(ws + WS_U))
#define MN ((float*)(ws + WS_MN))
#define Zb ((bf16_t*)(ws + WS_Z))
#define RQ ((float*)(ws + WS_RQ))
#define RK ((float*)(ws + WS_RK))
#define CQN ((float*)(ws + WS_CQN))
#define CKVN ((float*)(ws + WS_CKVN))
#define KPER ((float*)(ws + WS_KPER))
#define Q ((float*)(ws + WS_Q))
#define QLAT ((float*)(ws + WS_QLAT))
#define QPE ((float*)(ws + WS_QPE))
#define ORETb ((bf16_t*)(ws + WS_ORET))
#define OLAT ((float*)(ws + WS_OLAT))
#define OX ((float*)(ws + WS_OX))
#define OMLA ((float*)(ws + WS_OMLA))
#define ORETN ((float*)(ws + WS_ORETN))
#define ARET ((float*)(ws + WS_ARET))
#define AMLA ((float*)(ws + WS_AMLA))
#define AX ((float*)(ws + WS_AX))
#define MIX ((float*)(ws + WS_MIX))
#define HPb ((bf16_t*)(ws + WS_HP))
#define Hb ((bf16_t*)(ws + WS_H))
#define F ((float*)(ws + WS_F))
#define GU ((float*)(ws + WS_GG))
#define FOb ((bf16_t*)(ws + WS_FO))
#define WinT ((bf16_t*)(ws + WS_WIN_T))
#define WmkvT ((bf16_t*)(ws + WS_WMKV_T))
#define WuqT ((bf16_t*)(ws + WS_WUQ_T))
#define WcatT ((bf16_t*)(ws + WS_WRO_T))
#define CATb ((bf16_t*)(ws + WS_ORETNB))
#define WroT ((bf16_t*)(ws + WS_WRO_T))
#define WmoT ((bf16_t*)(ws + WS_WMO_T))
#define WxoT ((bf16_t*)(ws + WS_WXO_T))
#define WoT ((bf16_t*)(ws + WS_WO_T))
#define WguT ((bf16_t*)(ws + WS_WGU_T))
#define WdT ((bf16_t*)(ws + WS_WD_T))
#define Ub ((bf16_t*)(ws + WS_UB))
#define MNb ((bf16_t*)(ws + WS_MNB))
#define CQNb ((bf16_t*)(ws + WS_CQNB))
#define ORETNb ((bf16_t*)(ws + WS_ORETNB))
#define OMLAb ((bf16_t*)(ws + WS_OMLAB))
#define OXb ((bf16_t*)(ws + WS_OXB))
#define MIXb ((bf16_t*)(ws + WS_MIXB))
#define Fb ((bf16_t*)(ws + WS_FB))
#define ACTb ((bf16_t*)(ws + WS_ACTB))
#define WukT ((bf16_t*)(ws + WS_WUK_T))
#define WuvT ((bf16_t*)(ws + WS_WUV_T))
#define CKVNb ((bf16_t*)(ws + WS_CKVNB))
#define KPERb ((bf16_t*)(ws + WS_KPERB))
#define XQb ((bf16_t*)(ws + WS_XQB))
#define MKb ((bf16_t*)(ws + WS_MKB))
#define MVT ((bf16_t*)(ws + WS_MVT))
#define KN ((bf16_t*)(ws + WS_KN))
#define VT ((bf16_t*)(ws + WS_VT))
#define Qb ((bf16_t*)(ws + WS_QB))
#define RQt ((bf16_t*)(ws + WS_RQT))
#define RKt ((bf16_t*)(ws + WS_RKT))
#define RKtT ((bf16_t*)(ws + WS_RKTT))
#define RVT ((bf16_t*)(ws + WS_RVT))
#define UT ((float*)(ws + WS_UT))
#define SPT ((bf16_t*)(ws + WS_SPT))
#define QPEb ((bf16_t*)(ws + WS_QPEB))
#define WukB ((bf16_t*)(ws + WS_WUKB))
#define PART ((float*)(ws + WS_PART))
#define SGb ((bf16_t*)(ws + WS_SGB))
#define SRGb ((bf16_t*)(ws + WS_SRGB))
#define T0b ((bf16_t*)(ws + WS_T0B))
#define T1b ((bf16_t*)(ws + WS_T1B))
#define QLATb ((bf16_t*)(ws + WS_QLATB))
#define PO ((float*)(ws + WS_PO))
#define PML ((float*)(ws + WS_PML))
    if (IN(0)) { PHASE_IDS
        for (int i = bid * NTHREADS + tid; i < NPOS * 64 + NPOS * 32; i += G * NTHREADS) {
            const bool a = i < NPOS * 64; const int j = a ? i : i - NPOS * 64; const int half = a ? 64 : 32;
            const int p = j / half, f = j % half; const int pos = p < SEQ ? p : PAST + (p - SEQ);
            const float inv = powf(10000.0f, -(float)f / (float)half);
            const float ang = (float)pos * inv;
            double rev = (double)ang * 0.15915494309189535; rev -= floor(rev);
            const float r = (float)rev;
            const float sn = __builtin_amdgcn_sinf(r), cs = __builtin_amdgcn_cosf(r);
            if (a) { COSA[j] = cs; SINA[j] = sn; } else { COSB[j] = cs; SINB[j] = sn; }
        }
#pragma unroll 1
        for (int pass = 0; pass < 2; ++pass) {
            const int nrows = pass ? NB * NMEM : NT; const float* gsrc = pass ? g_mem : g_mix_pre; bf16_t* dst = pass ? MNb : Ub;
#define P0_SRC(r_) (pass ? mem_prompt + (size_t)(r_) * DM : (r_) < NP ? x_prompt + (size_t)(r_) * DM : x_sample + (size_t)((r_) - NP) * DM)
#define P0_LOAD(r_, A_) do { const float* s_ = P0_SRC(r_); _Pragma("unroll") for (int j_ = 0; j_ < 4; ++j_) A_[j_] = *(const f32x4*)(s_ + 4 * lane + 256 * j_); } while (0)
            f32x4 gv[4];
#pragma unroll
            for (int j = 0; j < 4; ++j) gv[j] = *(const f32x4*)(gsrc + 4 * lane + 256 * j);
#pragma unroll 1
            for (int row0 = gw; row0 < nrows; row0 += 4 * NGW) {
                f32x4 a[4][4];
#pragma unroll
                for (int k = 0; k < 4; ++k) { const int r = row0 + k * NGW; if (r < nrows) P0_LOAD(r, a[k]); }
#pragma unroll
                for (int k = 0; k < 4; ++k) { const int r = row0 + k * NGW;
                    if (r < nrows) { float ss = 0.f;
#pragma unroll
                        for (int j = 0; j < 4; ++j) ss += a[k][j][0] * a[k][j][0] + a[k][j][1] * a[k][j][1] + a[k][j][2] * a[k][j][2] + a[k][j][3] * a[k][j][3];
                        const float rs = rsqrtf(wave_sum(ss) * (1.f / DM) + EPS);
#pragma unroll
                        for (int j = 0; j < 4; ++j) { const f32x4 v = a[k][j] * rs * gv[j]; *(u32x2_t*)(dst + (size_t)r * DM + 4 * lane + 256 * j) = (u32x2_t){cvtpk(v[0], v[1]), cvtpk(v[2], v[3])}; } } }
            }
#undef P0_LOAD
#undef P0_SRC
        }
        {
            LAS float* scr = lds + wave * (64 * 33);
            int rot = 0;
            transpose_w(w_in, 1024, DIN, WinT, 1024, 0, scr, gw, NGW, lane, rot);
            for (int i = bid * NTHREADS + tid; i < (ZLD - DIN) * 1024 / 2; i += G * NTHREADS) ((unsigned*)(WinT + (size_t)DIN * 1024))[i] = 0u;
            for (int i = bid * NTHREADS + tid; i < MH * KVL * DNOPE / 4; i += G * NTHREADS) { const f32x4 v = *(const f32x4*)(w_uk + 4 * (size_t)i); *(u32x2_t*)(WukB + 4 * (size_t)i) = (u32x2_t){cvtpk(v[0], v[1]), cvtpk(v[2], v[3])}; }
            transpose_w(w_mem_k, 1024, 256, WmkvT, 1024, 0, scr, gw, NGW, lane, rot);
            transpose_w(w_mem_v, 1024, 256, WmkvT, 1024, 256, scr, gw, NGW, lane, rot);
            transpose_w(w_uq, QL, 1536, WuqT, QL, 0, scr, gw, NGW, lane, rot);
            for (int hh = 0; hh < MH; ++hh) { transpose_w(w_uk + (size_t)hh * KVL * DNOPE, KVL, DNOPE, WukT, KVL, hh * DNOPE, scr, gw, NGW, lane, rot);
                                              transpose_w(w_uv + (size_t)hh * KVL * DVH, KVL, DVH, WuvT, KVL, hh * DVH, scr, gw, NGW, lane, rot); }
        }
    }
    SEAM(0);
    if (IN(1)) {
        static_assert(WS_MNB == WS_UB + (size_t)NT * 1024 * 2 && WS_WMKV_T == WS_WIN_T + (size_t)ZLD * 1024 * 2, "P1 stacks Ub|MNb and WinT|WmkvT");
        { pg8::Gemm g{Ub, WinT, NT + NB * NMEM, ZLD + 512, 1024, 1024, 1024}; pg8::P1Order S; S.init(G, bid); pg8::EpiP1 E{Zb, ZLD, out + O_MKP, out + O_MVP, SRGb, SGb, C_RG, C_G};
          pg8::gemm_phase<pg8::EpiP1, pg8::P1Order, true, true>(ldsb, g, S, E); }
        __syncthreads();
        if (bid >= 72 || G != 256) {
            const int fb = G == 256 ? bid - 72 : bid, FG = G == 256 ? G - 72 : G; const int lane = threadIdx.x & 63, wave = threadIdx.x >> 6, gw = fb * NWAVES + wave, NGW = FG * NWAVES;
            LAS float* scr = lds + wave * (64 * 33);
            int rot = 0;
            transpose_w(w_gate, 1024, DFF, WguT, 1024, 0, scr, gw, NGW, lane, rot, 2);
            transpose_w(w_up, 1024, DFF, WguT, 1024, 1, scr, gw, NGW, lane, rot, 2);
            transpose_w(w_down, DFF, 1024, WdT, DFF, 0, scr, gw, NGW, lane, rot);
            transpose_w(w_ret_o, 1024, 1024, WcatT, CATLD, 0, scr, gw, NGW, lane, rot);
            transpose_w(w_mla_o, 1024, 1024, WcatT + 1024, CATLD, 0, scr, gw, NGW, lane, rot);
            transpose_w(w_x_o, 256, 1024, WcatT + 2048, CATLD, 0, scr, gw, NGW, lane, rot);
            transpose_w(w_out, 1024, 1024, WoT, 1024, 0, scr, gw, NGW, lane, rot);
        }
        __syncthreads();
        { pg8::Gemm g{WinT + (size_t)C_RV * 1024, Ub, 1024, NP, 1024, 1024, 1024}; pg8::StaticOrder S; S.init(1024, NP, G, bid); pg8::EpiBf16S E{RVT, NT};
          GEMM_PHASE(pg8::EpiBf16S, ldsb, g, S, E); }
    }
    SEAM(1);
    if (IN(2)) { PHASE_IDS
        {   constexpr int row_base = 0;
            {
                const int hq = lane >> 4, f4 = (lane & 15) * 4;
#define P2_LOAD(r_, Q1_, Q2_, K1_, K2_, CQ_, CV_, P1_, P2_, CA_, SA_, CB_, SB_, P_) do { const bf16_t* z_ = Zb + (size_t)(row_base + (r_)) * ZLD; P_ = pos_index(row_base + (r_)); \
                Q1_ = *(const u32x2_t*)(z_ + C_RQ + hq * RDK + f4); Q2_ = *(const u32x2_t*)(z_ + C_RQ + hq * RDK + 64 + f4); K1_ = *(const u32x2_t*)(z_ + C_RK + hq * RDK + f4); K2_ = *(const u32x2_t*)(z_ + C_RK + hq * RDK + 64 + f4); \
                CQ_ = (u32x4_t){0u, 0u, 0u, 0u}; if (lane < 48) CQ_ = *(const u32x4_t*)(z_ + C_CQ + 8 * lane); CV_ = *(const u32x2_t*)(z_ + C_CKV + 4 * lane); \
                P1_ = (u32x2_t){0u, 0u}; P2_ = P1_; CB_ = (f32x4){0.f, 0.f, 0.f, 0.f}; SB_ = CB_; \
                if (lane < 8) { P1_ = *(const u32x2_t*)(z_ + C_KPE + 4 * lane); P2_ = *(const u32x2_t*)(z_ + C_KPE + 32 + 4 * lane); CB_ = *(const f32x4*)(COSB + P_ * 32 + 4 * lane); SB_ = *(const f32x4*)(SINB + P_ * 32 + 4 * lane); } \
                CA_ = *(const f32x4*)(COSA + P_ * 64 + f4); SA_ = *(const f32x4*)(SINA + P_ * 64 + f4); } while (0)
#define BLO(x_) __builtin_bit_cast(float, (x_) << 16)
#define BHI(x_) __builtin_bit_cast(float, (x_) & 0xffff0000u)
                struct P2Row { u32x2_t q1, q2, k1, k2, cv, p1, p2; u32x4_t cq8; f32x4 ca, sa, cb, sb; int p; };
#pragma unroll 1
                for (int row0 = gw; row0 < NT; row0 += 4 * NGW) {
                    P2Row R[4];
#pragma unroll
                    for (int k = 0; k < 4; ++k) { const int r = row0 + k * NGW; if (r < NT) P2_LOAD(r, R[k].q1, R[k].q2, R[k].k1, R[k].k2, R[k].cq8, R[k].cv, R[k].p1, R[k].p2, R[k].ca, R[k].sa, R[k].cb, R[k].sb, R[k].p); }
#pragma unroll
                    for (int k = 0; k < 4; ++k) { const int r = row0 + k * NGW;
                    if (r < NT) {
                    const u32x2_t q1 = R[k].q1, q2 = R[k].q2, k1 = R[k].k1, k2 = R[k].k2, cv = R[k].cv, p1 = R[k].p1, p2 = R[k].p2; const u32x4_t cq8 = R[k].cq8; const f32x4 ca = R[k].ca, sa = R[k].sa, cb = R[k].cb, sb = R[k].sb; const int p = R[k].p;
                    const int row = row_base + r; const int il = p & 127; const bool prompt = row < NP;
                    {
                        const float x1q[4] = {BLO(q1.x), BHI(q1.x), BLO(q1.y), BHI(q1.y)}, x2q[4] = {BLO(q2.x), BHI(q2.x), BLO(q2.y), BHI(q2.y)};
                        const float x1k[4] = {BLO(k1.x), BHI(k1.x), BLO(k1.y), BHI(k1.y)}, x2k[4] = {BLO(k2.x), BHI(k2.x), BLO(k2.y), BHI(k2.y)};
                        const float sc = 0.08838834764831845f;
                        float oq1[4], oq2[4], ok1[4], ok2[4];
#pragma unroll
                        for (int e = 0; e < 4; ++e) { oq1[e] = x1q[e] * ca[e] - x2q[e] * sa[e]; oq2[e] = x1q[e] * sa[e] + x2q[e] * ca[e];
                            ok1[e] = (x1k[e] * ca[e] - x2k[e] * sa[e]) * sc; ok2[e] = (x1k[e] * sa[e] + x2k[e] * ca[e]) * sc; }
                        if (prompt) {
                            const float fq = __expf((float)(il - 127) * lg_gamma(hq)), fk = 1.f / fq;
                            *(u32x2_t*)(RQt + (size_t)row * 512 + hq * RDK + f4) = (u32x2_t){cvtpk(oq1[0] * fq, oq1[1] * fq), cvtpk(oq1[2] * fq, oq1[3] * fq)};
                            *(u32x2_t*)(RQt + (size_t)row * 512 + hq * RDK + 64 + f4) = (u32x2_t){cvtpk(oq2[0] * fq, oq2[1] * fq), cvtpk(oq2[2] * fq, oq2[3] * fq)};
                            const u32x2_t kb1 = {cvtpk(ok1[0] * fk, ok1[1] * fk), cvtpk(ok1[2] * fk, ok1[3] * fk)}, kb2 = {cvtpk(ok2[0] * fk, ok2[1] * fk), cvtpk(ok2[2] * fk, ok2[3] * fk)};
                            *(u32x2_t*)(RKt + (size_t)row * 512 + hq * RDK + f4) = kb1; *(u32x2_t*)(RKt + (size_t)row * 512 + hq * RDK + 64 + f4) = kb2;
                        } else {
                            *(f32x4*)(RQ + (size_t)row * 512 + hq * RDK + f4) = (f32x4){oq1[0], oq1[1], oq1[2], oq1[3]}; *(f32x4*)(RQ + (size_t)row * 512 + hq * RDK + 64 + f4) = (f32x4){oq2[0], oq2[1], oq2[2], oq2[3]};
                            *(f32x4*)(RK + (size_t)row * 512 + hq * RDK + f4) = (f32x4){ok1[0], ok1[1], ok1[2], ok1[3]}; *(f32x4*)(RK + (size_t)row * 512 + hq * RDK + 64 + f4) = (f32x4){ok2[0], ok2[1], ok2[2], ok2[3]};
                        }
                    }
                    {
                        const float c_[8] = {BLO(cq8.x), BHI(cq8.x), BLO(cq8.y), BHI(cq8.y), BLO(cq8.z), BHI(cq8.z), BLO(cq8.w), BHI(cq8.w)};
                        float ss = 0.f;
#pragma unroll
                        for (int e = 0; e < 8; ++e) ss += c_[e] * c_[e];
                        const float rr = rsqrtf(wave_sum(ss) * (1.f / QL) + EPS);
                        if (lane < 48) { const f32x4 g0 = *(const f32x4*)(g_qlat + 8 * lane), g1 = *(const f32x4*)(g_qlat + 8 * lane + 4);
                            *(u32x4_t*)(CQNb + (size_t)row * QL + 8 * lane) = (u32x4_t){cvtpk(c_[0] * rr * g0[0], c_[1] * rr * g0[1]), cvtpk(c_[2] * rr * g0[2], c_[3] * rr * g0[3]),
                                                                                     cvtpk(c_[4] * rr * g1[0], c_[5] * rr * g1[1]), cvtpk(c_[6] * rr * g1[2], c_[7] * rr * g1[3])}; }
                    }
                    {
                        const float v_[4] = {BLO(cv.x), BHI(cv.x), BLO(cv.y), BHI(cv.y)};
                        const float rr = rsqrtf(wave_sum(v_[0] * v_[0] + v_[1] * v_[1] + v_[2] * v_[2] + v_[3] * v_[3]) * (1.f / KVL) + EPS);
                        const f32x4 g0 = *(const f32x4*)(g_kvlat + 4 * lane); const f32x4 o_ = {v_[0] * rr * g0[0], v_[1] * rr * g0[1], v_[2] * rr * g0[2], v_[3] * rr * g0[3]};
                        float* ockv = row < NP ? out + O_CKVP + (size_t)row * KVL : out + O_CKVS + (size_t)(row - NP) * KVL;
                        *(f32x4*)(ockv + 4 * lane) = o_; if (!prompt) *(f32x4*)(CKVN + (size_t)row * KVL + 4 * lane) = o_;
                        *(u32x2_t*)(CKVNb + (size_t)row * KVL + 4 * lane) = (u32x2_t){cvtpk(o_[0], o_[1]), cvtpk(o_[2], o_[3])};
                    }
                    if (lane < 8) {
                        const float x1[4] = {BLO(p1.x), BHI(p1.x), BLO(p1.y), BHI(p1.y)}, x2[4] = {BLO(p2.x), BHI(p2.x), BLO(p2.y), BHI(p2.y)};
                        f32x4 o1, o2;
#pragma unroll
                        for (int e = 0; e < 4; ++e) { o1[e] = x1[e] * cb[e] - x2[e] * sb[e]; o2[e] = x1[e] * sb[e] + x2[e] * cb[e]; }
                        if (!prompt) { *(f32x4*)(KPER + (size_t)row * DROPE + 4 * lane) = o1; *(f32x4*)(KPER + (size_t)row * DROPE + 32 + 4 * lane) = o2; }
                        float* okpe = row < NP ? out + O_KPEP + (size_t)row * DROPE : out + O_KPES + (size_t)(row - NP) * DROPE;
                        *(f32x4*)(okpe + 4 * lane) = o1; *(f32x4*)(okpe + 32 + 4 * lane) = o2;
                        *(u32x2_t*)(KPERb + (size_t)row * DROPE + 4 * lane) = (u32x2_t){cvtpk(o1[0], o1[1]), cvtpk(o1[2], o1[3])}; *(u32x2_t*)(KPERb + (size_t)row * DROPE + 32 + 4 * lane) = (u32x2_t){cvtpk(o2[0], o2[1]), cvtpk(o2[2], o2[3])};
                    }
                    } }
                }
#undef P2_LOAD
            }
        }
    }
    if (IN(2)) { PHASE_IDS
        for (int i = bid * NTHREADS + tid; i < NB * NMEM * 256; i += G * NTHREADS) { MKb[i] = f2bf(out[O_MKP + i]);
            const int f = i / (NB * NMEM), r = i - f * (NB * NMEM); MVT[i] = f2bf(out[O_MVP + (size_t)r * 256 + f]); }
    }
    SEAM(2);
    if (IN(3)) { pg8::Gemm g{CQNb, WuqT, NT, 1536, QL, QL, QL}; pg8::StaticOrder S; S.init(NT, 1536, G, bid); pg8::EpiBf16S E{Qb, 1536};
        GEMM_PHASE(pg8::EpiBf16S, ldsb, g, S, E);
        __syncthreads();
        { pg8::Gemm g2{CKVNb, WukT, NP, 1024, KVL, KVL, KVL}; pg8::StaticOrder S2; S2.init(NP, 1024, G, bid); pg8::EpiBf16S E2{KN, 1024}; GEMM_PHASE(pg8::EpiBf16S, ldsb, g2, S2, E2); }
        __syncthreads();
        { pg8::Gemm g3{WuvT, CKVNb, 1024, NP, KVL, KVL, KVL}; pg8::StaticOrder S3; S3.init(1024, NP, G, bid); pg8::EpiBf16S E3{VT, NP}; GEMM_PHASE(pg8::EpiBf16S, ldsb, g3, S3, E3); }
        }
    SEAM(3);
    if (IN(4)) { PHASE_IDS
        {
            const int hd = lane >> 3, f4 = (lane & 7) * 4;
#define P4_LOAD(r_, X1_, X2_, C_, S_) do { const bf16_t* q_ = Qb + (size_t)(r_) * 1536 + hd * DQH + DNOPE + f4; X1_ = *(const u32x2_t*)q_; X2_ = *(const u32x2_t*)(q_ + 32); \
            const int p_ = pos_index(r_); C_ = *(const f32x4*)(COSB + p_ * 32 + f4); S_ = *(const f32x4*)(SINB + p_ * 32 + f4); } while (0)
#pragma unroll 1
            for (int row0 = gw; row0 < NT; row0 += 4 * NGW) {
                u32x2_t x1[4], x2[4]; f32x4 cb[4], sb[4];
#pragma unroll
                for (int k = 0; k < 4; ++k) { const int r = row0 + k * NGW; if (r < NT) P4_LOAD(r, x1[k], x2[k], cb[k], sb[k]); }
#pragma unroll
                for (int k = 0; k < 4; ++k) { const int r = row0 + k * NGW;
                    if (r < NT) {
                        const float a0 = __builtin_bit_cast(float, x1[k].x << 16), a1 = __builtin_bit_cast(float, x1[k].x & 0xffff0000u), a2 = __builtin_bit_cast(float, x1[k].y << 16), a3 = __builtin_bit_cast(float, x1[k].y & 0xffff0000u);
                        const float b0 = __builtin_bit_cast(float, x2[k].x << 16), b1 = __builtin_bit_cast(float, x2[k].x & 0xffff0000u), b2 = __builtin_bit_cast(float, x2[k].y << 16), b3 = __builtin_bit_cast(float, x2[k].y & 0xffff0000u);
                        bf16_t* o_ = QPEb + (size_t)r * 512 + hd * DROPE + f4;
                        *(u32x2_t*)o_ = (u32x2_t){cvtpk(a0 * cb[k][0] - b0 * sb[k][0], a1 * cb[k][1] - b1 * sb[k][1]), cvtpk(a2 * cb[k][2] - b2 * sb[k][2], a3 * cb[k][3] - b3 * sb[k][3])};
                        *(u32x2_t*)(o_ + 32) = (u32x2_t){cvtpk(a0 * sb[k][0] + b0 * cb[k][0], a1 * sb[k][1] + b1 * cb[k][1]), cvtpk(a2 * sb[k][2] + b2 * cb[k][2], a3 * sb[k][3] + b3 * cb[k][3])}; } }
            }
#undef P4_LOAD
        }
        for (int wt = gw; wt < MH * 16 * 2; wt += NGW) {
            const int lh = wt & 1, rb = (wt >> 1) & 15, head = wt >> 5; const int l31 = lane & 31, h8 = lane >> 5;
            f32x16 acc[4];
#pragma unroll
            for (int k_ = 0; k_ < 4; ++k_)
#pragma unroll
                for (int i = 0; i < 16; ++i) acc[k_][i] = 0.f;
            const bf16_t* ap = Qb + ((size_t)NP + 32 * rb + l31) * 1536 + head * DQH + 8 * h8;
            const bf16_t* bp = WukB + ((size_t)head * KVL + 128 * lh + l31) * DNOPE + 8 * h8;
#pragma unroll
            for (int s_ = 0; s_ < 8; ++s_) { const bf16x8 a = *(const bf16x8*)(ap + 16 * s_);
#pragma unroll
                for (int k_ = 0; k_ < 4; ++k_) { const bf16x8 b_ = *(const bf16x8*)(bp + (size_t)(32 * k_) * DNOPE + 16 * s_); acc[k_] = MFMA32(a, b_, acc[k_]); } }
#pragma unroll
            for (int k_ = 0; k_ < 4; ++k_)
#pragma unroll
                for (int i = 0; i < 16; ++i) QLATb[(size_t)(32 * rb + crow(i, h8)) * 2048 + head * KVL + 128 * lh + 32 * k_ + l31] = f2bf(acc[k_][i]);
        }
    }
    SEAM(4);
    if (IN(5)) { PHASE_IDS
        auto compute_units = [&]() __attribute__((always_inline)) {
        if (args.sub & 2) for (int v = bid; v < NB * MH * 4; v += G) {
            const int it = ((v & 7) * 8 + (v >> 5)) * 4 + ((v >> 3) & 3);
            const int pr = __builtin_amdgcn_readfirstlane(it & 3), hh = __builtin_amdgcn_readfirstlane((it >> 2) & 7), b = __builtin_amdgcn_readfirstlane(it >> 5);
#pragma unroll 1
            for (int half = 0; half < 2; ++half) { const int qb = __builtin_amdgcn_readfirstlane(half ? pr : 7 - pr); const size_t row0 = (size_t)b * SEQ + qb * 256;
                SrcMlaP src{KN, KPERb, VT, Qb, QPEb, b, hh, row0};
                flash_unit<192, 128, true>(ldsb, src, qb * 256, 4 * (qb + 1), CATb + row0 * CATLD + 1024 + hh * DVH, CATLD, 0.07216878364870322f * 1.4426950408889634f); }
        }
        if (args.sub & 4) ret_fused_phase(ldsb, RQt, RKt, RVT, ORETb, out + O_RETP, bid, G);
        if (args.sub & 16) for (int it = bid; it < NB * XH * 8; it += G) {
            const int qb = __builtin_amdgcn_readfirstlane(it & 7), hh = __builtin_amdgcn_readfirstlane((it >> 3) & 3), b = __builtin_amdgcn_readfirstlane(it >> 5); const size_t row0 = (size_t)b * SEQ + qb * 256;
            SrcMemP src{MKb, MVT, Zb + C_XQ, b, hh, row0};
            flash_unit<64, 64, false>(ldsb, src, 0, 4, CATb + row0 * CATLD + 2048 + hh * XHD, CATLD, 0.125f * 1.4426950408889634f);
        }
        };
        const bool compute_first = ((bid >> 3) & 1) != 0;
        if (compute_first) compute_units();
        if (args.sub & 1) for (int it = bid; it < DB * MS_NSPLIT; it += G) { const int split = __builtin_amdgcn_readfirstlane(it % MS_NSPLIT), b = __builtin_amdgcn_readfirstlane(it / MS_NSPLIT);
            mla_sample_unit(ldsb, cache_ckv, cache_kpe, page_table, QLATb, QPEb, PO, PML, b, split, 0.07216878364870322f * 1.4426950408889634f); }
        if (args.sub & 8) for (int it = bid; it < DB * RH; it += G) {
            const int h = it & 3, b = it >> 2; const float lg = lg_gamma(h);
            const float* s0 = state_ret + (size_t)it * RDK * RDV;
            float* so = out + O_RETS + (size_t)it * RDK * RDV;
            LAS float* inner = lds;
            LAS float* qk = lds + 16;
            LAS float* vls = lds + 1040;
            LAS float* red = lds + 2064;
            f32x4 sv[16], vv[4];
#pragma unroll
            for (int r = 0; r < 16; ++r) sv[r] = __builtin_nontemporal_load((const f32x4*)(s0 + (size_t)(wave + 8 * r) * RDV + 4 * lane));
#pragma unroll
            for (int j = 0; j < DS; ++j) { const u32x2_t t_ = *(const u32x2_t*)(Zb + ((size_t)NP + b * DS + j) * ZLD + C_RV + h * RDV + 4 * lane); vv[j] = (f32x4){BLO(t_.x), BHI(t_.x), BLO(t_.y), BHI(t_.y)}; }
            __syncthreads();
            for (int i = tid; i < 1024; i += NTHREADS) { const int which = i >> 9, ti = (i >> 7) & 3, d = i & 127; const size_t row = (size_t)NP + b * DS + ti;
                qk[i] = which ? RK[row * 512 + h * RDK + d] : RQ[row * 512 + h * RDK + d]; }
            if (wave == 0) {
#pragma unroll
                for (int j = 0; j < DS; ++j) *(LAS f32x4*)(vls + j * 256 + 4 * lane) = vv[j]; }
            __syncthreads();
            for (int pr = wave; pr < 16; pr += NWAVES) { const int i = pr >> 2, j = pr & 3;
                float s_ = qk[i * 128 + lane] * qk[512 + j * 128 + lane] + qk[i * 128 + 64 + lane] * qk[512 + j * 128 + 64 + lane];
                s_ = wave_sum(s_);
                if (lane == 0) inner[pr] = (j <= i) ? s_ * __expf((float)(i - j) * lg) : 0.f; }
            const float g4 = __expf(4.f * lg), gk0 = __expf(3.f * lg), gk1 = __expf(2.f * lg), gk2 = __expf(lg);
            f32x4 po[4];
#pragma unroll
            for (int i = 0; i < 4; ++i) po[i] = (f32x4){0.f, 0.f, 0.f, 0.f};
#pragma unroll
            for (int r = 0; r < 16; ++r) { const int d = wave + 8 * r; const f32x4 sx = sv[r];
                f32x4 a = sx * g4 + (gk0 * qk[512 + d]) * vv[0] + (gk1 * qk[512 + 128 + d]) * vv[1] + (gk2 * qk[512 + 256 + d]) * vv[2] + qk[512 + 384 + d] * vv[3];
                __builtin_nontemporal_store(a, (f32x4*)(so + (size_t)d * RDV + 4 * lane));
#pragma unroll
                for (int i = 0; i < 4; ++i) po[i] += qk[i * 128 + d] * sx; }
#pragma unroll
            for (int i = 0; i < 4; ++i) *(LAS f32x4*)(red + (wave * 4 + i) * 256 + 4 * lane) = po[i];
            __syncthreads();
            {
                const int i = tid >> 7, e2 = (tid & 127) * 2;
                float o0 = 0.f, o1 = 0.f;
#pragma unroll
                for (int w_ = 0; w_ < NWAVES; ++w_) { o0 += red[(w_ * 4 + i) * 256 + e2]; o1 += red[(w_ * 4 + i) * 256 + e2 + 1]; }
                const float gi = __expf((float)(i + 1) * lg); o0 *= gi; o1 *= gi;
#pragma unroll
                for (int j = 0; j < DS; ++j) { const float w_ = inner[i * 4 + j]; o0 += w_ * vls[j * 256 + e2]; o1 += w_ * vls[j * 256 + e2 + 1]; }
                *(unsigned*)(ORETb + ((size_t)NP + b * DS + i) * 1024 + h * RDV + e2) = cvtpk(o0, o1);
            }
        }
        if (args.sub & 32) for (int it = bid; it < DB * 2; it += G) {
            const int hp = it & 1, b = it >> 1, kh = lane >> 5, hl = (lane >> 4) & 1;
            LAS float* sc = lds;
            LAS float* red = lds + 2048;
            const float* kb_ = cache_mem_k + (size_t)b * NMEM * 256 + hp * 128 + 4 * (lane & 31); const float* vb_ = cache_mem_v + (size_t)b * NMEM * 256 + hp * 128 + 4 * (lane & 31);
            f32x4 qr[4];
#pragma unroll
            for (int q = 0; q < DS; ++q) { const u32x2_t t_ = *(const u32x2_t*)(Zb + ((size_t)NP + b * DS + q) * ZLD + C_XQ + hp * 128 + 4 * (lane & 31)); qr[q] = (f32x4){BLO(t_.x), BHI(t_.x), BLO(t_.y), BHI(t_.y)}; }
            __syncthreads();
            f32x4 kv[16];
#pragma unroll
            for (int kk = 0; kk < 16; ++kk) kv[kk] = __builtin_nontemporal_load((const f32x4*)(kb_ + (size_t)(32 * wave + 2 * kk + kh) * 256));
#pragma unroll
            for (int kk = 0; kk < 16; ++kk) { const int key = 32 * wave + 2 * kk + kh;
                float pq[4];
#pragma unroll
                for (int q = 0; q < 4; ++q) { float a = kv[kk][0] * qr[q][0] + kv[kk][1] * qr[q][1] + kv[kk][2] * qr[q][2] + kv[kk][3] * qr[q][3];
                    a += __shfl_xor(a, 1); a += __shfl_xor(a, 2); a += __shfl_xor(a, 4); a += __shfl_xor(a, 8); pq[q] = a; }
                if ((lane & 15) == 0) {
#pragma unroll
                    for (int q = 0; q < 4; ++q) sc[(q * 2 + hl) * 256 + key] = pq[q] * (0.125f * 1.4426950408889634f); } }
#pragma unroll
            for (int kk = 0; kk < 16; ++kk) kv[kk] = __builtin_nontemporal_load((const f32x4*)(vb_ + (size_t)(32 * wave + 2 * kk + kh) * 256));
            __syncthreads();
            {
                f32x4 v = *(LAS f32x4*)(sc + wave * 256 + 4 * lane);
                const float mx = wave_max(fmaxf(fmaxf(v[0], v[1]), fmaxf(v[2], v[3])));
#pragma unroll
                for (int e = 0; e < 4; ++e) v[e] = __builtin_amdgcn_exp2f(v[e] - mx);
                const float inv = 1.f / wave_sum(v[0] + v[1] + v[2] + v[3]);
                *(LAS f32x4*)(sc + wave * 256 + 4 * lane) = v * inv; }
            __syncthreads();
            f32x4 acc[4];
#pragma unroll
            for (int q = 0; q < 4; ++q) acc[q] = (f32x4){0.f, 0.f, 0.f, 0.f};
#pragma unroll
            for (int kk = 0; kk < 16; ++kk) { const int key = 32 * wave + 2 * kk + kh;
#pragma unroll
                for (int q = 0; q < 4; ++q) acc[q] += sc[(q * 2 + hl) * 256 + key] * kv[kk]; }
#pragma unroll
            for (int q = 0; q < 4; ++q) *(LAS f32x4*)(red + ((wave * 2 + kh) * 4 + q) * 128 + 4 * (lane & 31)) = acc[q];
            __syncthreads();
            { const int q = tid >> 7, e = tid & 127; float o0 = 0.f;
#pragma unroll
              for (int w_ = 0; w_ < 2 * NWAVES; ++w_) o0 += red[(w_ * 4 + q) * 128 + e];
              const float o1 = __shfl_xor(o0, 1);
              if ((tid & 1) == 0) *(unsigned*)(CATb + ((size_t)NP + b * DS + q) * CATLD + 2048 + hp * 128 + e) = cvtpk(o0, o1); }
        }
        if (!compute_first) compute_units();
    }
    SEAM(5);
    if (IN(6)) { PHASE_IDS
        for (int task = bid; task < (NS / 32) * MH; task += G) {
            const int head = task & 7, rb = task >> 3, b = 8 * rb + wave; const float c2 = 0.07216878364870322f * 1.4426950408889634f;
            constexpr int OLP = 264;
            LAS bf16_t* ol = (LAS bf16_t*)ldsb;
            __syncthreads();
            float kn[DS][5];
#pragma unroll
            for (int j = 0; j < DS; ++j) { const size_t krow = (size_t)NP + b * DS + j;
#pragma unroll
                for (int c = 0; c < 5; ++c) { const int d = lane + 64 * c; kn[j][c] = d < KVL ? CKVN[krow * KVL + d] : KPER[krow * DROPE + (d - KVL)]; } }
#pragma unroll
            for (int t = 0; t < DS; ++t) {
                const int qi = t * 8 + head; const size_t qrow = (size_t)b * DS + t;
                float qv[5];
#pragma unroll
                for (int c = 0; c < 5; ++c) { const int d = lane + 64 * c; const bf16_t raw = d < KVL ? QLATb[qrow * 2048 + head * KVL + d] : QPEb[(NP + qrow) * 512 + head * DROPE + (d - KVL)];
                    qv[c] = __builtin_bit_cast(float, (unsigned)raw << 16); }
                float sc[DS]; float M = -INFINITY;
#pragma unroll
                for (int j = 0; j < DS; ++j) { float a_ = 0.f;
#pragma unroll
                    for (int c = 0; c < 5; ++c) a_ += qv[c] * kn[j][c];
                    a_ = wave_sum(a_) * c2; sc[j] = (j <= t) ? a_ : -INFINITY; M = fmaxf(M, sc[j]); }
                float ms[MS_NSPLIT], ls[MS_NSPLIT];
#pragma unroll
                for (int sp = 0; sp < MS_NSPLIT; ++sp) { const int item = b * MS_NSPLIT + sp; ms[sp] = PML[(item * 32 + qi) * 2]; ls[sp] = PML[(item * 32 + qi) * 2 + 1]; M = fmaxf(M, ms[sp]); }
                float L = 0.f; float acc[4] = {0.f, 0.f, 0.f, 0.f};
#pragma unroll
                for (int sp = 0; sp < MS_NSPLIT; ++sp) { const int item = b * MS_NSPLIT + sp; const float wgt = __builtin_amdgcn_exp2f(ms[sp] - M); L += ls[sp] * wgt;
#pragma unroll
                    for (int c = 0; c < 4; ++c) acc[c] += wgt * PO[((size_t)item * 32 + qi) * KVL + lane + 64 * c]; }
#pragma unroll
                for (int j = 0; j < DS; ++j) { const float wgt = __builtin_amdgcn_exp2f(sc[j] - M); L += wgt;
#pragma unroll
                    for (int c = 0; c < 4; ++c) acc[c] += wgt * kn[j][c]; }
                const float inv = 1.f / L;
#pragma unroll
                for (int c = 0; c < 4; ++c) ol[(4 * wave + t) * OLP + lane + 64 * c] = f2bf(acc[c] * inv);
            }
            __syncthreads();
            if (wave < 4) {
                const int l31 = lane & 31, h8 = lane >> 5;
                f32x16 acc;
#pragma unroll
                for (int i = 0; i < 16; ++i) acc[i] = 0.f;
                const bf16_t* bp = WuvT + (size_t)(head * DVH + 32 * wave + l31) * KVL + 8 * h8;
#pragma unroll
                for (int s_ = 0; s_ < 16; ++s_) { const bf16x8 a_ = *(const LAS bf16x8*)(ol + l31 * OLP + 16 * s_ + 8 * h8); const bf16x8 b_ = *(const bf16x8*)(bp + 16 * s_); acc = MFMA32(a_, b_, acc); }
#pragma unroll
                for (int i = 0; i < 16; ++i) CATb[((size_t)NP + 32 * rb + crow(i, h8)) * CATLD + 1024 + head * DVH + 32 * wave + l31] = f2bf(acc[i]);
            }
        }
        {
#pragma unroll 1
            for (int row0 = gw; row0 < NT; row0 += 4 * NGW) {
                u32x2_t oa[4][4], gz[4][4];
#pragma unroll
                for (int k = 0; k < 4; ++k) { const int r = row0 + k * NGW;
                    if (r < NT) {
#pragma unroll
                        for (int j = 0; j < 4; ++j) { oa[k][j] = *(const u32x2_t*)(ORETb + (size_t)r * 1024 + 4 * lane + 256 * j); gz[k][j] = *(const u32x2_t*)(SRGb + (size_t)r * 1024 + 4 * lane + 256 * j); } } }
#pragma unroll
                for (int k = 0; k < 4; ++k) { const int r = row0 + k * NGW;
                    if (r < NT) {
#pragma unroll
                        for (int j = 0; j < 4; ++j) { const f32x4 a = bf4_to_f32(oa[k][j].x, oa[k][j].y), g_ = bf4_to_f32(gz[k][j].x, gz[k][j].y);
                            const float ss = wave_sum(a[0] * a[0] + a[1] * a[1] + a[2] * a[2] + a[3] * a[3]);
                            const float rr = rsqrtf(ss * (1.f / RDV) + EPS);
                            *(u32x2_t*)(CATb + (size_t)r * CATLD + 4 * lane + 256 * j) = (u32x2_t){cvtpk(g_[0] * a[0] * rr, g_[1] * a[1] * rr), cvtpk(g_[2] * a[2] * rr, g_[3] * a[3] * rr)}; } } }
            }
        }
    }
    SEAM(6);
    if (IN(7)) {
        { pg8::StaticOrder S; S.init(NP, 1024, G, bid); pg8::Gemm g{CATb, WcatT, NP, 1024, CATLD, CATLD, CATLD}; pg8::EpiGate3 E{SGb, MIXb, 1024, 16, 32};
          pg8::gemm_phase<pg8::EpiGate3, pg8::StaticOrder, true, true>(ldsb, g, S, E); }
        __syncthreads();
        { pg8::Gemm g{CATb, WcatT, NT, 1024, 256, CATLD, CATLD, 256}; pg8::SplitOrder SS{9, bid}; pg8::EpiPart E{PART}; GEMM_SPLIT(ldsb, g, SS, E); }
    }
    SEAM(7);
    if (IN(8)) { PHASE_IDS
        for (int i = bid * NTHREADS + tid; i < NS * 256; i += G * NTHREADS) { const int r = i >> 8, c4 = (i & 255) * 4; const size_t o_ = (size_t)r * 1024 + c4;
            f32x4 mix = {0.f, 0.f, 0.f, 0.f};
#pragma unroll
            for (int br = 0; br < 3; ++br) { f32x4 a = *(const f32x4*)(PART + (size_t)(br == 2 ? 8 : 4 * br) * (512 * 1024) + o_);
                if (br < 2) {
#pragma unroll
                    for (int k_ = 1; k_ < 4; ++k_) a += *(const f32x4*)(PART + (size_t)(4 * br + k_) * (512 * 1024) + o_); }
                const u32x2_t gq = *(const u32x2_t*)(SGb + (size_t)(NP + r) * 3072 + br * 1024 + c4);
                mix[0] += a[0] * __builtin_bit_cast(float, gq.x << 16); mix[1] += a[1] * __builtin_bit_cast(float, gq.x & 0xffff0000u);
                mix[2] += a[2] * __builtin_bit_cast(float, gq.y << 16); mix[3] += a[3] * __builtin_bit_cast(float, gq.y & 0xffff0000u); }
            *(u32x2_t*)(MIXb + (size_t)(NP + r) * 1024 + c4) = (u32x2_t){cvtpk(mix[0], mix[1]), cvtpk(mix[2], mix[3])}; }
    }
    SEAM(8);
    if (IN(9)) { pg8::Gemm g{MIXb, WoT, NP, 1024, 1024, 1024, 1024}; pg8::StaticOrder S; S.init(NP, 1024, G, bid); pg8::EpiBf16S E{HPb, 1024};
        GEMM_PHASE(pg8::EpiBf16S, ldsb, g, S, E);
        __syncthreads();
        { pg8::Gemm g2{MIXb, WoT, NT, 1024, 256, 1024, 1024, 256}; pg8::SplitOrder SS{4, bid}; pg8::EpiPart E2{PART}; GEMM_SPLIT(ldsb, g2, SS, E2); } }
    SEAM(9);
    if (IN(10)) { PHASE_IDS
        f32x4 gp[4], gf[4];
#pragma unroll
        for (int j = 0; j < 4; ++j) { gp[j] = *(const f32x4*)(g_mix_post + 4 * lane + 256 * j); gf[j] = *(const f32x4*)(g_ffn_pre + 4 * lane + 256 * j); }
        auto finish_row = [&](const int row, f32x4 (&a)[4], const f32x4 (&b)[4]) __attribute__((always_inline)) {
            float ss = 0.f;
#pragma unroll
            for (int j = 0; j < 4; ++j) ss += a[j][0] * a[j][0] + a[j][1] * a[j][1] + a[j][2] * a[j][2] + a[j][3] * a[j][3];
            float r = rsqrtf(wave_sum(ss) * (1.f / DM) + EPS); ss = 0.f;
#pragma unroll
            for (int j = 0; j < 4; ++j) { a[j] = b[j] + a[j] * r * gp[j]; *(u32x2_t*)(Hb + (size_t)row * DM + 4 * lane + 256 * j) = (u32x2_t){cvtpk(a[j][0], a[j][1]), cvtpk(a[j][2], a[j][3])};
                ss += a[j][0] * a[j][0] + a[j][1] * a[j][1] + a[j][2] * a[j][2] + a[j][3] * a[j][3]; }
            r = rsqrtf(wave_sum(ss) * (1.f / DM) + EPS);
#pragma unroll
            for (int j = 0; j < 4; ++j) { const f32x4 f_ = a[j] * r * gf[j]; *(u32x2_t*)(Fb + (size_t)row * DM + 4 * lane + 256 * j) = (u32x2_t){cvtpk(f_[0], f_[1]), cvtpk(f_[2], f_[3])}; }
        };
#pragma unroll 1
        for (int row0 = gw; row0 < NP; row0 += 4 * NGW) {
            u32x2_t hp[4][4]; f32x4 xb[4][4];
#pragma unroll
            for (int k = 0; k < 4; ++k) { const int r = row0 + k * NGW;
                if (r < NP) {
#pragma unroll
                    for (int j = 0; j < 4; ++j) { hp[k][j] = *(const u32x2_t*)(HPb + (size_t)r * DM + 4 * lane + 256 * j); xb[k][j] = *(const f32x4*)(x_prompt + (size_t)r * DM + 4 * lane + 256 * j); } } }
#pragma unroll
            for (int k = 0; k < 4; ++k) { const int r = row0 + k * NGW;
                if (r < NP) { f32x4 a[4];
#pragma unroll
                    for (int j = 0; j < 4; ++j) a[j] = bf4_to_f32(hp[k][j].x, hp[k][j].y);
                    finish_row(r, a, xb[k]); } }
        }
        for (int r = NP + gw; r < NT; r += NGW) { f32x4 a[4], b[4];
#pragma unroll
            for (int j = 0; j < 4; ++j) { const float* p_ = PART + (size_t)(r - NP) * DM + 4 * lane + 256 * j;
                a[j] = (*(const f32x4*)p_ + *(const f32x4*)(p_ + 512 * 1024)) + (*(const f32x4*)(p_ + 2 * 512 * 1024) + *(const f32x4*)(p_ + 3 * 512 * 1024));
                b[j] = *(const f32x4*)(x_sample + (size_t)(r - NP) * DM + 4 * lane + 256 * j); }
            finish_row(r, a, b); }
    }
    SEAM(10);
    if (IN(11)) {
        pg8::Gemm g{Fb, WguT, NT, 2 * DFF, 1024, 1024, 1024}; pg8::StaticOrder S; S.init(NT, 2 * DFF, G, bid); pg8::EpiSwiGLU E{ACTb, DFF};
        GEMM_PHASE(pg8::EpiSwiGLU, ldsb, g, S, E);
    }
    SEAM(11);
    if (IN(13)) { pg8::Gemm g{ACTb, WdT, NP, 1024, DFF, DFF, DFF}; pg8::StaticOrder S; S.init(NP, 1024, G, bid); pg8::EpiBf16S E{FOb, 1024};
        GEMM_PHASE(pg8::EpiBf16S, ldsb, g, S, E);
        __syncthreads();
        { pg8::Gemm g2{ACTb, WdT, NT, 1024, 256, DFF, DFF, 256}; pg8::SplitOrder SS{11, bid}; pg8::EpiPart E2{PART}; GEMM_SPLIT(ldsb, g2, SS, E2); } }
    SEAM(13);
    if (IN(14)) { PHASE_IDS
        f32x4 gp[4];
#pragma unroll
        for (int j = 0; j < 4; ++j) gp[j] = *(const f32x4*)(g_ffn_post + 4 * lane + 256 * j);
#pragma unroll 1
        for (int row0 = gw; row0 < NP; row0 += 4 * NGW) {
            u32x2_t fa[4][4], hb[4][4];
#pragma unroll
            for (int k = 0; k < 4; ++k) { const int r = row0 + k * NGW;
                if (r < NP) {
#pragma unroll
                    for (int j = 0; j < 4; ++j) { fa[k][j] = *(const u32x2_t*)(FOb + (size_t)r * DM + 4 * lane + 256 * j); hb[k][j] = *(const u32x2_t*)(Hb + (size_t)r * DM + 4 * lane + 256 * j); } } }
#pragma unroll
            for (int k = 0; k < 4; ++k) { const int r = row0 + k * NGW;
                if (r < NP) { f32x4 a[4]; float ss = 0.f;
#pragma unroll
                    for (int j = 0; j < 4; ++j) { a[j] = bf4_to_f32(fa[k][j].x, fa[k][j].y); ss += a[j][0] * a[j][0] + a[j][1] * a[j][1] + a[j][2] * a[j][2] + a[j][3] * a[j][3]; }
                    const float rs = rsqrtf(wave_sum(ss) * (1.f / DM) + EPS);
                    float* y = out + O_YP + (size_t)r * DM;
#pragma unroll
                    for (int j = 0; j < 4; ++j) *(f32x4*)(y + 4 * lane + 256 * j) = bf4_to_f32(hb[k][j].x, hb[k][j].y) + a[j] * rs * gp[j]; } }
        }
        for (int r = NP + gw; r < NT; r += NGW) { f32x4 a[4]; float ss = 0.f;
#pragma unroll
            for (int j = 0; j < 4; ++j) { const float* p_ = PART + (size_t)(r - NP) * DM + 4 * lane + 256 * j; f32x4 a_ = *(const f32x4*)p_;
#pragma unroll
                for (int k_ = 1; k_ < 11; ++k_) a_ += *(const f32x4*)(p_ + (size_t)k_ * 512 * 1024);
                a[j] = a_; ss += a_[0] * a_[0] + a_[1] * a_[1] + a_[2] * a_[2] + a_[3] * a_[3]; }
            const float rs = rsqrtf(wave_sum(ss) * (1.f / DM) + EPS);
            float* y = out + O_YS + (size_t)(r - NP) * DM;
#pragma unroll
            for (int j = 0; j < 4; ++j) { const u32x2_t h_ = *(const u32x2_t*)(Hb + (size_t)r * DM + 4 * lane + 256 * j); *(f32x4*)(y + 4 * lane + 256 * j) = bf4_to_f32(h_.x, h_.y) + a[j] * rs * gp[j]; } }
    }
#undef IN
#undef SEAM
#undef PHASE_IDS
}
#undef x_prompt
#undef x_sample
#undef mem_prompt
#undef cache_ckv
#undef cache_kpe
#undef page_table
#undef state_ret
#undef cache_mem_k
#undef cache_mem_v
#undef g_mix_pre
#undef g_mix_post
#undef g_ffn_pre
#undef g_ffn_post
#undef g_mem
#undef g_qlat
#undef g_kvlat
#undef w_in
#undef w_uq
#undef w_uk
#undef w_uv
#undef w_mem_k
#undef w_mem_v
#undef w_ret_o
#undef w_mla_o
#undef w_x_o
#undef w_out
#undef w_gate
#undef w_up
#undef w_down
#undef COSA
#undef SINA
#undef COSB
#undef SINB
#undef U
#undef MN
#undef Zb
#undef RQ
#undef RK
#undef CQN
#undef CKVN
#undef KPER
#undef Q
#undef QLAT
#undef QPE
#undef ORETb
#undef OLAT
#undef OX
#undef OMLA
#undef ORETN
#undef ARET
#undef AMLA
#undef AX
#undef MIX
#undef HPb
#undef Hb
#undef F
#undef GU
#undef FOb
#undef WinT
#undef WmkvT
#undef WuqT
#undef WcatT
#undef CATb
#undef WroT
#undef WmoT
#undef WxoT
#undef WoT
#undef WguT
#undef WdT
#undef Ub
#undef MNb
#undef CQNb
#undef ORETNb
#undef OMLAb
#undef OXb
#undef MIXb
#undef Fb
#undef ACTb
#undef WukT
#undef WuvT
#undef CKVNb
#undef KPERb
#undef XQb
#undef MKb
#undef MVT
#undef KN
#undef VT
#undef Qb
#undef RQt
#undef RKt
#undef RKtT
#undef RVT
#undef UT
#undef SPT
#undef QPEb
#undef WukB
#undef PART
#undef SGb
#undef SRGb
#undef T0b
#undef T1b
#undef QLATb
#undef PO
#undef PML
constexpr int N_PHASES = 15;
}

extern "C" void kernel_launch(void* const* d_in, const int* in_sizes, int n_in, void* d_out, int out_size, void* d_ws, size_t ws_size, hipStream_t stream) {
    static int grid = 0;
    if (grid == 0) {
        if (n_in != 29 || (size_t)out_size != O_END || ws_size < WS_END) { fprintf(stderr, "kernel_launch: unexpected shapes: n_in %d out %d ws %zu (need %zu)\n", n_in, out_size, ws_size, (size_t)WS_END); grid = -1; return; }
        int dev = 0, cus = 0, per_cu = 0;
        if (hipGetDevice(&dev) != hipSuccess || hipDeviceGetAttribute(&cus, hipDeviceAttributeMultiprocessorCount, dev) != hipSuccess) { grid = -1; return; }
        if (hipFuncSetAttribute((const void*)fwd_kernel, hipFuncAttributeMaxDynamicSharedMemorySize, LDS_BYTES) != hipSuccess) { fprintf(stderr, "kernel_launch: hipFuncSetAttribute failed\n"); grid = -1; return; }
        if (hipOccupancyMaxActiveBlocksPerMultiprocessor(&per_cu, (const void*)fwd_kernel, NTHREADS, LDS_BYTES) != hipSuccess || per_cu < 1) { fprintf(stderr, "kernel_launch: occupancy query says %d\n", per_cu); per_cu = 1; }
        (void)hipGetLastError();
        grid = cus;
    }
    if (grid < 0) return;
    (void)hipMemsetAsync((char*)d_ws + WS_CTL, 0, CTL_BYTES, stream);
    Args a{};
    for (int i = 0; i < 29; ++i) a.in[i] = (const float*)d_in[i];
    a.out = (float*)d_out; a.ws = (unsigned char*)d_ws;
#if MK_ONE_LAUNCH
    a.ph_lo = 0; a.ph_hi = N_PHASES; a.sub = 0xff;
    hipLaunchKernelGGL(fwd_kernel, dim3(grid), dim3(NTHREADS), LDS_BYTES, stream, a);
#if PROBE_DUP >= 0
    a.ph_lo = PROBE_DUP; a.ph_hi = PROBE_DUP + 1; a.sub = PROBE_SUB;
    for (int r = 0; r < PROBE_REP; ++r) hipLaunchKernelGGL(fwd_kernel, dim3(grid), dim3(NTHREADS), LDS_BYTES, stream, a);
#endif
#else
    a.sub = 0xff; for (int p = 0; p < N_PHASES; ++p) { a.ph_lo = p; a.ph_hi = p + 1; hipLaunchKernelGGL(fwd_kernel, dim3(grid), dim3(NTHREADS), LDS_BYTES, stream, a); }
#endif
}
```

Before: 1.387 ms.

## Absorb W_uk into W_uq and apply query RoPE inside attention consumers

Precomputes the product of w_uk and w_uq per head during weight setup, so the sample-path query latent comes straight out of the phase-3 GEMM as extra output columns through a custom tile order and epilogue. This removes phase 4, the separate query-RoPE pass and the MFMA latent-projection pass, along with its seam barrier. Query rotary embedding is now applied on the fly in the flash, MLA-sample and merge consumers from cos/sin tables. The phase-2 row loop is also changed from 4-row batched loads to a one-row-ahead software prefetch. The risks are extra bf16 rounding from the precomputed weight product, a slightly larger GEMM, and redundant RoPE work in each consumer.

Result: no change. 1.367 ms (-1.5%).

```diff
diff --git a/kernel.hip b/kernel.hip
--- a/kernel.hip
+++ b/kernel.hip
@@ -121,7 +121,8 @@
 constexpr size_t WS_T0B = WS_SRGB + (size_t)NT * 1024 * 2;
 constexpr size_t WS_T1B = WS_T0B + (size_t)NT * 1024 * 2;
 constexpr size_t WS_WUKB = WS_T1B + (size_t)NT * 1024 * 2;
-constexpr size_t WS_END = WS_WUKB + (size_t)8 * 256 * 128 * 2;
+constexpr size_t WS_WUQABS = al256(WS_WUKB + (size_t)8 * 256 * 128 * 2);
+constexpr size_t WS_END = WS_WUQABS + (size_t)(1536 + 2048) * 384 * 2;
 
 static_assert(WS_OMLAB == WS_ORETNB + (size_t)NT * 1024 * 2 && WS_OXB == WS_OMLAB + (size_t)NT * 1024 * 2 && WS_MIXB == WS_OXB + (size_t)NT * 256 * 2, "CATb = [o_ret_n | o_mla | o_x] rows of 2304");
 static_assert(WS_WMO_T == WS_WRO_T + (size_t)1024 * 1024 * 2 && WS_WXO_T == WS_WMO_T + (size_t)1024 * 1024 * 2 && WS_WO_T == WS_WXO_T + (size_t)1024 * 256 * 2, "WcatT = [w_ret_o | w_mla_o | w_x_o]^T rows of 2304");
@@ -365,6 +366,34 @@
                     EG_ONE(w.x, v0[0], v0[1], gq.x, tq.x) EG_ONE(w.y, v0[2], v0[3], gq.y, tq.y) EG_ONE(w.z, v1[0], v1[1], gq.z, tq.z) EG_ONE(w.w, v1[2], v1[3], gq.w, tq.w)
 #undef EG_ONE
                     *(u32x4*)(tout + r * ldc + c) = w; } }
+    }
+};
+struct P3Order {
+    StaticOrder so;
+    __host__ __device__ void init(int G_, int c_) { so.init(66 * 256, 1536, G_, c_); }
+    __host__ __device__ bool next(int i, Unit& u) const {
+        const long L = (long)i * so.G + so.c;
+        if (L < 396) return so.next(i, u);
+        const int idx = (int)L - 396; if (idx >= 16) return false;
+        u.pm = 64 + idx / 8; u.pn = 6 + idx % 8; u.ks = 0; return true;
+    }
+    __device__ __forceinline__ void a_ready(const Unit&) const {}
+    __device__ __forceinline__ void done(const Unit&) const {}
+};
+struct EpiQ {
+    static constexpr bool PERM = true, AFTER_DRAIN = false, HAS_MID = false;
+    bf16_t* Q; bf16_t* QL_; int np;
+    __device__ __forceinline__ void operator()(const f32x4 (&acc)[2][2][4][2], const Unit& u, int wr, int wc, int fr, int fq) const {
+        const bool ab = u.pn >= 6; const int ldc = ab ? 2048 : 1536;
+        const int row0 = u.pm * BM + wr * 64 + fr - (ab ? np : 0), col0 = (u.pn - (ab ? 6 : 0)) * BM + wc * 32 + 8 * fq; bf16_t* O = ab ? QL_ : Q;
+#pragma unroll
+        for (int ai = 0; ai < 2; ++ai)
+#pragma unroll
+            for (int m = 0; m < 4; ++m) { bf16_t* rowp = O + (size_t)(row0 + ai * HALF + m * 16) * ldc + col0;
+#pragma unroll
+                for (int bj = 0; bj < 2; ++bj) { const f32x4 v0 = acc[ai][bj][m][0], v1 = acc[ai][bj][m][1];
+                    u32x4 w; w.x = cvt_pk_bf16(v0[0], v0[1]); w.y = cvt_pk_bf16(v0[2], v0[3]); w.z = cvt_pk_bf16(v1[0], v1[1]); w.w = cvt_pk_bf16(v1[2], v1[3]);
+                    *(u32x4*)(rowp + bj * HALF) = w; } }
     }
 };
 struct EpiGate3 {
@@ -680,6 +709,7 @@
     bf16x8 qf[KS];
 #pragma unroll
     for (int s_ = 0; s_ < KS; ++s_) qf[s_] = src.qfrag(32 * w + l31, s_, h);
+    src.post_q(qf, 32 * w + l31, h);
     f32x16 o[NBLK];
 #pragma unroll
     for (int b = 0; b < NBLK; ++b)
@@ -772,13 +802,28 @@
         for (int g = 0; g < 4; ++g) { u32x2_t pk; pk.x = cvtpk(o[b][4 * g + 0] * inv, o[b][4 * g + 1] * inv); pk.y = cvtpk(o[b][4 * g + 2] * inv, o[b][4 * g + 3] * inv);
             *(u32x2_t*)(orow + 32 * b + 8 * g + 4 * h) = pk; }
 }
-struct SrcMlaP { const bf16_t* kn; const bf16_t* kpe; const bf16_t* vt; const bf16_t* qraw; const bf16_t* qpe; int b, hh; size_t row0;
-    DI bf16x8 qfrag(int r, int s_, int h8) const { return s_ < 8 ? *(const bf16x8*)(qraw + (row0 + r) * 1536 + hh * DQH + 16 * s_ + 8 * h8) : *(const bf16x8*)(qpe + (row0 + r) * 512 + hh * DROPE + 16 * (s_ - 8) + 8 * h8); }
+DI void rope_frag_pair(bf16x8& x1, bf16x8& x2, const float* __restrict__ cosr, const float* __restrict__ sinr, int f0) {
+    const f32x4 c0 = *(const f32x4*)(cosr + f0), c1 = *(const f32x4*)(cosr + f0 + 4), s0 = *(const f32x4*)(sinr + f0), s1 = *(const f32x4*)(sinr + f0 + 4);
+    const u32x4_t a = __builtin_bit_cast(u32x4_t, x1), b = __builtin_bit_cast(u32x4_t, x2); u32x4_t oa, ob;
+#define RFP_ONE(i_, cl_, ch_, sl_, sh_) { const float al = __builtin_bit_cast(float, a[i_] << 16), ah = __builtin_bit_cast(float, a[i_] & 0xffff0000u), bl = __builtin_bit_cast(float, b[i_] << 16), bh = __builtin_bit_cast(float, b[i_] & 0xffff0000u); \
+        oa[i_] = cvtpk(al * (cl_) - bl * (sl_), ah * (ch_) - bh * (sh_)); ob[i_] = cvtpk(al * (sl_) + bl * (cl_), ah * (sh_) + bh * (ch_)); }
+    RFP_ONE(0, c0[0], c0[1], s0[0], s0[1]) RFP_ONE(1, c0[2], c0[3], s0[2], s0[3]) RFP_ONE(2, c1[0], c1[1], s1[0], s1[1]) RFP_ONE(3, c1[2], c1[3], s1[2], s1[3])
+#undef RFP_ONE
+    x1 = __builtin_bit_cast(bf16x8, oa); x2 = __builtin_bit_cast(bf16x8, ob);
+}
+struct SrcMlaP { const bf16_t* kn; const bf16_t* kpe; const bf16_t* vt; const bf16_t* qraw; const float* cosb; const float* sinb; int b, hh; size_t row0;
+    DI bf16x8 qfrag(int r, int s_, int h8) const { return *(const bf16x8*)(qraw + (row0 + r) * 1536 + hh * DQH + 16 * s_ + 8 * h8); }
+    template <int KS_> DI void post_q(bf16x8 (&qf)[KS_], int r, int h8) const {
+        const int p = (int)((row0 + r) & (SEQ - 1));
+#pragma unroll
+        for (int j = 0; j < 2; ++j) rope_frag_pair(qf[8 + j], qf[10 + j], cosb + p * 32, sinb + p * 32, 16 * j + 8 * h8);
+    }
     DI u32x4_t kpiece(int key, int d8) const { const size_t row = (size_t)b * SEQ + key;
         return d8 < 16 ? *(const u32x4_t*)(kn + row * 1024 + hh * DNOPE + d8 * 8) : *(const u32x4_t*)(kpe + row * DROPE + (d8 - 16) * 8); }
     DI u32x4_t vpiece(int dv, int key0) const { return *(const u32x4_t*)(vt + (size_t)(hh * DVH + dv) * NP + (size_t)b * SEQ + key0); } };
 struct SrcMemP { const bf16_t* mk; const bf16_t* mvt; const bf16_t* xq; int b, hh; size_t row0;
     DI bf16x8 qfrag(int r, int s_, int h8) const { return *(const bf16x8*)(xq + (row0 + r) * ZLD + hh * XHD + 16 * s_ + 8 * h8); }
+    template <int KS_> DI void post_q(bf16x8 (&)[KS_], int, int) const {}
     DI u32x4_t kpiece(int key, int d8) const { return *(const u32x4_t*)(mk + ((size_t)b * NMEM + key) * 256 + hh * XHD + d8 * 8); }
     DI u32x4_t vpiece(int dv, int key0) const { return *(const u32x4_t*)(mvt + (size_t)(hh * XHD + dv) * (NB * NMEM) + (size_t)b * NMEM + key0); } };
 
@@ -787,7 +832,7 @@
 DI s16x4 vtr(const LAS unsigned char* p) { return __builtin_bit_cast(s16x4, __builtin_amdgcn_ds_read_tr16_b64_v4i16((LAS v4i16_t*)p)); }
 constexpr int MS_NSPLIT = 2, MS_KEYS = PAST / MS_NSPLIT, MS_TILES = MS_KEYS / 64;
 DI void mla_sample_unit(LAS unsigned char* lds, const float* __restrict__ cckv, const float* __restrict__ ckpe, const int* __restrict__ pt,
-                        const bf16_t* __restrict__ QLATb, const bf16_t* __restrict__ QPEb, float* __restrict__ PO, float* __restrict__ PML, int b, int split, float c2) {
+                        const bf16_t* __restrict__ QLATb, const bf16_t* __restrict__ Qraw, const float* __restrict__ cosb, const float* __restrict__ sinb, float* __restrict__ PO, float* __restrict__ PML, int b, int split, float c2) {
     constexpr int KP = 328, KBYTES = 64 * KP * 2, SP = 68;
     LAS float* Sc = (LAS float*)(lds + 2 * KBYTES);
     const int tid = threadIdx.x, lane = tid & 63, w = __builtin_amdgcn_readfirstlane(tid >> 6), l31 = lane & 31, hh = lane >> 5, l15 = lane & 15, g4 = lane >> 4;
@@ -795,11 +840,12 @@
     bf16x8 qf[10];
     { const int qi = 16 * qg + l15, t = qi >> 3, head = qi & 7;
       const bf16_t* ql = QLATb + (size_t)(b * DS + t) * 2048 + head * KVL + 8 * g4;
-      const bf16_t* qp = QPEb + (size_t)(NP + b * DS + t) * 512 + head * DROPE + 8 * g4;
+      const bf16_t* qp = Qraw + (size_t)(NP + b * DS + t) * 1536 + head * DQH + DNOPE + 8 * g4;
 #pragma unroll
       for (int s_ = 0; s_ < 8; ++s_) qf[s_] = *(const bf16x8*)(ql + 32 * s_);
 #pragma unroll
-      for (int s_ = 0; s_ < 2; ++s_) qf[8 + s_] = *(const bf16x8*)(qp + 32 * s_); }
+      for (int s_ = 0; s_ < 2; ++s_) qf[8 + s_] = *(const bf16x8*)(qp + 32 * s_);
+      rope_frag_pair(qf[8], qf[9], cosb + (SEQ + t) * 32, sinb + (SEQ + t) * 32, 8 * g4); }
     f32x16 o;
 #pragma unroll
     for (int i = 0; i < 16; ++i) o[i] = 0.f;
@@ -1077,7 +1123,8 @@
 #define FOb ((bf16_t*)(ws + WS_FO))
 #define WinT ((bf16_t*)(ws + WS_WIN_T))
 #define WmkvT ((bf16_t*)(ws + WS_WMKV_T))
-#define WuqT ((bf16_t*)(ws + WS_WUQ_T))
+#define WuqT ((bf16_t*)(ws + WS_WUQABS))
+#define WabsT ((bf16_t*)(ws + WS_WUQABS) + (size_t)1536 * 384)
 #define WcatT ((bf16_t*)(ws + WS_WRO_T))
 #define CATb ((bf16_t*)(ws + WS_ORETNB))
 #define WroT ((bf16_t*)(ws + WS_WRO_T))
@@ -1162,7 +1209,6 @@
             int rot = 0;
             transpose_w(w_in, 1024, DIN, WinT, 1024, 0, scr, gw, NGW, lane, rot);
             for (int i = bid * NTHREADS + tid; i < (ZLD - DIN) * 1024 / 2; i += G * NTHREADS) ((unsigned*)(WinT + (size_t)DIN * 1024))[i] = 0u;
-            for (int i = bid * NTHREADS + tid; i < MH * KVL * DNOPE / 4; i += G * NTHREADS) { const f32x4 v = *(const f32x4*)(w_uk + 4 * (size_t)i); *(u32x2_t*)(WukB + 4 * (size_t)i) = (u32x2_t){cvtpk(v[0], v[1]), cvtpk(v[2], v[3])}; }
             transpose_w(w_mem_k, 1024, 256, WmkvT, 1024, 0, scr, gw, NGW, lane, rot);
             transpose_w(w_mem_v, 1024, 256, WmkvT, 1024, 256, scr, gw, NGW, lane, rot);
             transpose_w(w_uq, QL, 1536, WuqT, QL, 0, scr, gw, NGW, lane, rot);
@@ -1187,6 +1233,20 @@
             transpose_w(w_mla_o, 1024, 1024, WcatT + 1024, CATLD, 0, scr, gw, NGW, lane, rot);
             transpose_w(w_x_o, 256, 1024, WcatT + 2048, CATLD, 0, scr, gw, NGW, lane, rot);
             transpose_w(w_out, 1024, 1024, WoT, 1024, 0, scr, gw, NGW, lane, rot);
+            for (int wt = gw; wt < MH * 8 * 12; wt += NGW) {
+                const int cb_ = wt % 12, lb_ = (wt / 12) & 7, head = wt / 96, l31 = lane & 31, h8 = lane >> 5;
+                f32x16 acc;
+#pragma unroll
+                for (int i = 0; i < 16; ++i) acc[i] = 0.f;
+                const float* ap = w_uk + ((size_t)head * KVL + 32 * lb_ + l31) * DNOPE + 8 * h8;
+                const float* bp = w_uq + (size_t)(32 * cb_ + l31) * 1536 + head * DQH + 8 * h8;
+#pragma unroll
+                for (int s_ = 0; s_ < 8; ++s_) { const f32x4 a0 = *(const f32x4*)(ap + 16 * s_), a1 = *(const f32x4*)(ap + 16 * s_ + 4), b0 = *(const f32x4*)(bp + 16 * s_), b1 = *(const f32x4*)(bp + 16 * s_ + 4);
+                    const u32x4_t ua = {cvtpk(a0[0], a0[1]), cvtpk(a0[2], a0[3]), cvtpk(a1[0], a1[1]), cvtpk(a1[2], a1[3])}, ub = {cvtpk(b0[0], b0[1]), cvtpk(b0[2], b0[3]), cvtpk(b1[0], b1[1]), cvtpk(b1[2], b1[3])};
+                    acc = MFMA32(__builtin_bit_cast(bf16x8, ua), __builtin_bit_cast(bf16x8, ub), acc); }
+#pragma unroll
+                for (int i = 0; i < 16; ++i) WabsT[((size_t)head * KVL + 32 * lb_ + crow(i, h8)) * QL + 32 * cb_ + l31] = f2bf(acc[i]);
+            }
         }
         __syncthreads();
         { pg8::Gemm g{WinT + (size_t)C_RV * 1024, Ub, 1024, NP, 1024, 1024, 1024}; pg8::StaticOrder S; S.init(1024, NP, G, bid); pg8::EpiBf16S E{RVT, NT};
@@ -1197,6 +1257,7 @@
         {   constexpr int row_base = 0;
             {
                 const int hq = lane >> 4, f4 = (lane & 15) * 4;
+                u32x2_t q1, q2, k1, k2, cv, p1, p2; u32x4_t cq8; f32x4 ca, sa, cb, sb; int p;
 #define P2_LOAD(r_, Q1_, Q2_, K1_, K2_, CQ_, CV_, P1_, P2_, CA_, SA_, CB_, SB_, P_) do { const bf16_t* z_ = Zb + (size_t)(row_base + (r_)) * ZLD; P_ = pos_index(row_base + (r_)); \
                 Q1_ = *(const u32x2_t*)(z_ + C_RQ + hq * RDK + f4); Q2_ = *(const u32x2_t*)(z_ + C_RQ + hq * RDK + 64 + f4); K1_ = *(const u32x2_t*)(z_ + C_RK + hq * RDK + f4); K2_ = *(const u32x2_t*)(z_ + C_RK + hq * RDK + 64 + f4); \
                 CQ_ = (u32x4_t){0u, 0u, 0u, 0u}; if (lane < 48) CQ_ = *(const u32x4_t*)(z_ + C_CQ + 8 * lane); CV_ = *(const u32x2_t*)(z_ + C_CKV + 4 * lane); \
@@ -1205,16 +1266,11 @@
                 CA_ = *(const f32x4*)(COSA + P_ * 64 + f4); SA_ = *(const f32x4*)(SINA + P_ * 64 + f4); } while (0)
 #define BLO(x_) __builtin_bit_cast(float, (x_) << 16)
 #define BHI(x_) __builtin_bit_cast(float, (x_) & 0xffff0000u)
-                struct P2Row { u32x2_t q1, q2, k1, k2, cv, p1, p2; u32x4_t cq8; f32x4 ca, sa, cb, sb; int p; };
-#pragma unroll 1
-                for (int row0 = gw; row0 < NT; row0 += 4 * NGW) {
-                    P2Row R[4];
-#pragma unroll
-                    for (int k = 0; k < 4; ++k) { const int r = row0 + k * NGW; if (r < NT) P2_LOAD(r, R[k].q1, R[k].q2, R[k].k1, R[k].k2, R[k].cq8, R[k].cv, R[k].p1, R[k].p2, R[k].ca, R[k].sa, R[k].cb, R[k].sb, R[k].p); }
-#pragma unroll
-                    for (int k = 0; k < 4; ++k) { const int r = row0 + k * NGW;
-                    if (r < NT) {
-                    const u32x2_t q1 = R[k].q1, q2 = R[k].q2, k1 = R[k].k1, k2 = R[k].k2, cv = R[k].cv, p1 = R[k].p1, p2 = R[k].p2; const u32x4_t cq8 = R[k].cq8; const f32x4 ca = R[k].ca, sa = R[k].sa, cb = R[k].cb, sb = R[k].sb; const int p = R[k].p;
+                int r = gw;
+                if (r < NT) P2_LOAD(r, q1, q2, k1, k2, cq8, cv, p1, p2, ca, sa, cb, sb, p);
+                for (; r < NT; r += NGW) {
+                    u32x2_t q1n, q2n, k1n, k2n, cvn, p1n, p2n; u32x4_t cq8n; f32x4 can, san, cbn, sbn; int pn;
+                    if (r + NGW < NT) P2_LOAD(r + NGW, q1n, q2n, k1n, k2n, cq8n, cvn, p1n, p2n, can, san, cbn, sbn, pn);
                     const int row = row_base + r; const int il = p & 127; const bool prompt = row < NP;
                     {
                         const float x1q[4] = {BLO(q1.x), BHI(q1.x), BLO(q1.y), BHI(q1.y)}, x2q[4] = {BLO(q2.x), BHI(q2.x), BLO(q2.y), BHI(q2.y)};
@@ -1263,7 +1319,7 @@
                         *(f32x4*)(okpe + 4 * lane) = o1; *(f32x4*)(okpe + 32 + 4 * lane) = o2;
                         *(u32x2_t*)(KPERb + (size_t)row * DROPE + 4 * lane) = (u32x2_t){cvtpk(o1[0], o1[1]), cvtpk(o1[2], o1[3])}; *(u32x2_t*)(KPERb + (size_t)row * DROPE + 32 + 4 * lane) = (u32x2_t){cvtpk(o2[0], o2[1]), cvtpk(o2[2], o2[3])};
                     }
-                    } }
+                    q1 = q1n; q2 = q2n; k1 = k1n; k2 = k2n; cq8 = cq8n; cv = cvn; p1 = p1n; p2 = p2n; ca = can; sa = san; cb = cbn; sb = sbn; p = pn;
                 }
 #undef P2_LOAD
             }
@@ -1274,55 +1330,14 @@
             const int f = i / (NB * NMEM), r = i - f * (NB * NMEM); MVT[i] = f2bf(out[O_MVP + (size_t)r * 256 + f]); }
     }
     SEAM(2);
-    if (IN(3)) { pg8::Gemm g{CQNb, WuqT, NT, 1536, QL, QL, QL}; pg8::StaticOrder S; S.init(NT, 1536, G, bid); pg8::EpiBf16S E{Qb, 1536};
-        GEMM_PHASE(pg8::EpiBf16S, ldsb, g, S, E);
+    if (IN(3)) { pg8::Gemm g{CQNb, WuqT, NT, 1536 + 2048, QL, QL, QL}; pg8::P3Order S; S.init(G, bid); pg8::EpiQ E{Qb, QLATb, NP};
+        pg8::gemm_phase<pg8::EpiQ, pg8::P3Order, true, true>(ldsb, g, S, E);
         __syncthreads();
         { pg8::Gemm g2{CKVNb, WukT, NP, 1024, KVL, KVL, KVL}; pg8::StaticOrder S2; S2.init(NP, 1024, G, bid); pg8::EpiBf16S E2{KN, 1024}; GEMM_PHASE(pg8::EpiBf16S, ldsb, g2, S2, E2); }
         __syncthreads();
         { pg8::Gemm g3{WuvT, CKVNb, 1024, NP, KVL, KVL, KVL}; pg8::StaticOrder S3; S3.init(1024, NP, G, bid); pg8::EpiBf16S E3{VT, NP}; GEMM_PHASE(pg8::EpiBf16S, ldsb, g3, S3, E3); }
         }
     SEAM(3);
-    if (IN(4)) { PHASE_IDS
-        {
-            const int hd = lane >> 3, f4 = (lane & 7) * 4;
-#define P4_LOAD(r_, X1_, X2_, C_, S_) do { const bf16_t* q_ = Qb + (size_t)(r_) * 1536 + hd * DQH + DNOPE + f4; X1_ = *(const u32x2_t*)q_; X2_ = *(const u32x2_t*)(q_ + 32); \
-            const int p_ = pos_index(r_); C_ = *(const f32x4*)(COSB + p_ * 32 + f4); S_ = *(const f32x4*)(SINB + p_ * 32 + f4); } while (0)
-#pragma unroll 1
-            for (int row0 = gw; row0 < NT; row0 += 4 * NGW) {
-                u32x2_t x1[4], x2[4]; f32x4 cb[4], sb[4];
-#pragma unroll
-                for (int k = 0; k < 4; ++k) { const int r = row0 + k * NGW; if (r < NT) P4_LOAD(r, x1[k], x2[k], cb[k], sb[k]); }
-#pragma unroll
-                for (int k = 0; k < 4; ++k) { const int r = row0 + k * NGW;
-                    if (r < NT) {
-                        const float a0 = __builtin_bit_cast(float, x1[k].x << 16), a1 = __builtin_bit_cast(float, x1[k].x & 0xffff0000u), a2 = __builtin_bit_cast(float, x1[k].y << 16), a3 = __builtin_bit_cast(float, x1[k].y & 0xffff0000u);
-                        const float b0 = __builtin_bit_cast(float, x2[k].x << 16), b1 = __builtin_bit_cast(float, x2[k].x & 0xffff0000u), b2 = __builtin_bit_cast(float, x2[k].y << 16), b3 = __builtin_bit_cast(float, x2[k].y & 0xffff0000u);
-                        bf16_t* o_ = QPEb + (size_t)r * 512 + hd * DROPE + f4;
-                        *(u32x2_t*)o_ = (u32x2_t){cvtpk(a0 * cb[k][0] - b0 * sb[k][0], a1 * cb[k][1] - b1 * sb[k][1]), cvtpk(a2 * cb[k][2] - b2 * sb[k][2], a3 * cb[k][3] - b3 * sb[k][3])};
-                        *(u32x2_t*)(o_ + 32) = (u32x2_t){cvtpk(a0 * sb[k][0] + b0 * cb[k][0], a1 * sb[k][1] + b1 * cb[k][1]), cvtpk(a2 * sb[k][2] + b2 * cb[k][2], a3 * sb[k][3] + b3 * cb[k][3])}; } }
-            }
-#undef P4_LOAD
-        }
-        for (int wt = gw; wt < MH * 16 * 2; wt += NGW) {
-            const int lh = wt & 1, rb = (wt >> 1) & 15, head = wt >> 5; const int l31 = lane & 31, h8 = lane >> 5;
-            f32x16 acc[4];
-#pragma unroll
-            for (int k_ = 0; k_ < 4; ++k_)
-#pragma unroll
-                for (int i = 0; i < 16; ++i) acc[k_][i] = 0.f;
-            const bf16_t* ap = Qb + ((size_t)NP + 32 * rb + l31) * 1536 + head * DQH + 8 * h8;
-            const bf16_t* bp = WukB + ((size_t)head * KVL + 128 * lh + l31) * DNOPE + 8 * h8;
-#pragma unroll
-            for (int s_ = 0; s_ < 8; ++s_) { const bf16x8 a = *(const bf16x8*)(ap + 16 * s_);
-#pragma unroll
-                for (int k_ = 0; k_ < 4; ++k_) { const bf16x8 b_ = *(const bf16x8*)(bp + (size_t)(32 * k_) * DNOPE + 16 * s_); acc[k_] = MFMA32(a, b_, acc[k_]); } }
-#pragma unroll
-            for (int k_ = 0; k_ < 4; ++k_)
-#pragma unroll
-                for (int i = 0; i < 16; ++i) QLATb[(size_t)(32 * rb + crow(i, h8)) * 2048 + head * KVL + 128 * lh + 32 * k_ + l31] = f2bf(acc[k_][i]);
-        }
-    }
-    SEAM(4);
     if (IN(5)) { PHASE_IDS
         auto compute_units = [&]() __attribute__((always_inline)) {
         if (args.sub & 2) for (int v = bid; v < NB * MH * 4; v += G) {
@@ -1330,7 +1345,7 @@
             const int pr = __builtin_amdgcn_readfirstlane(it & 3), hh = __builtin_amdgcn_readfirstlane((it >> 2) & 7), b = __builtin_amdgcn_readfirstlane(it >> 5);
 #pragma unroll 1
             for (int half = 0; half < 2; ++half) { const int qb = __builtin_amdgcn_readfirstlane(half ? pr : 7 - pr); const size_t row0 = (size_t)b * SEQ + qb * 256;
-                SrcMlaP src{KN, KPERb, VT, Qb, QPEb, b, hh, row0};
+                SrcMlaP src{KN, KPERb, VT, Qb, COSB, SINB, b, hh, row0};
                 flash_unit<192, 128, true>(ldsb, src, qb * 256, 4 * (qb + 1), CATb + row0 * CATLD + 1024 + hh * DVH, CATLD, 0.07216878364870322f * 1.4426950408889634f); }
         }
         if (args.sub & 4) ret_fused_phase(ldsb, RQt, RKt, RVT, ORETb, out + O_RETP, bid, G);
@@ -1343,7 +1358,7 @@
         const bool compute_first = ((bid >> 3) & 1) != 0;
         if (compute_first) compute_units();
         if (args.sub & 1) for (int it = bid; it < DB * MS_NSPLIT; it += G) { const int split = __builtin_amdgcn_readfirstlane(it % MS_NSPLIT), b = __builtin_amdgcn_readfirstlane(it / MS_NSPLIT);
-            mla_sample_unit(ldsb, cache_ckv, cache_kpe, page_table, QLATb, QPEb, PO, PML, b, split, 0.07216878364870322f * 1.4426950408889634f); }
+            mla_sample_unit(ldsb, cache_ckv, cache_kpe, page_table, QLATb, Qb, COSB, SINB, PO, PML, b, split, 0.07216878364870322f * 1.4426950408889634f); }
         if (args.sub & 8) for (int it = bid; it < DB * RH; it += G) {
             const int h = it & 3, b = it >> 2; const float lg = lg_gamma(h);
             const float* s0 = state_ret + (size_t)it * RDK * RDV;
@@ -1459,8 +1474,11 @@
                 const int qi = t * 8 + head; const size_t qrow = (size_t)b * DS + t;
                 float qv[5];
 #pragma unroll
-                for (int c = 0; c < 5; ++c) { const int d = lane + 64 * c; const bf16_t raw = d < KVL ? QLATb[qrow * 2048 + head * KVL + d] : QPEb[(NP + qrow) * 512 + head * DROPE + (d - KVL)];
+                for (int c = 0; c < 5; ++c) { const int d = lane + 64 * c; const bf16_t raw = d < KVL ? QLATb[qrow * 2048 + head * KVL + d] : Qb[(NP + qrow) * 1536 + head * DQH + DNOPE + (d - KVL)];
                     qv[c] = __builtin_bit_cast(float, (unsigned)raw << 16); }
+                {
+                    const float xp = __shfl_xor(qv[4], 32), cs = COSB[(SEQ + t) * 32 + (lane & 31)], sn = SINB[(SEQ + t) * 32 + (lane & 31)];
+                    qv[4] = lane < 32 ? qv[4] * cs - xp * sn : xp * sn + qv[4] * cs; }
                 float sc[DS]; float M = -INFINITY;
 #pragma unroll
                 for (int j = 0; j < DS; ++j) { float a_ = 0.f;
@@ -1690,6 +1708,7 @@
 #undef WinT
 #undef WmkvT
 #undef WuqT
+#undef WabsT
 #undef WcatT
 #undef CATb
 #undef WroT
```
